# Kernel tuning notes

Hardware: AMD Instinct MI355X
Metric: run time of the kernel (lower is better)

The kernel has to match this reference:

```python
"""Hybrid decoder block: parallel head groups (Hymba-style) of an HGRN2 gated linear
recurrence and a LongNet-style mixture of causal dilated sliding-window attentions.
Each branch carries a Mamba-style SiLU gate path; no separate channel mixer.

Inputs:
  x               (BATCH, SEQ, D_MODEL)            residual stream
  norm_w          (DEPTH, D_MODEL)                 pre-mixer RMSNorm gains
  w_in            (DEPTH, D_MODEL, IN_COLS)        single combined input projection
  hgrn_lb_logits  (DEPTH + 1, HG_HEADS * HG_DK)    shared lower-bound table (HGRN)
  hg_norm_w       (DEPTH, HG_HEADS * HG_DV)        per-head RMSNorm gains of HGRN2 readout
  w_out           (DEPTH, D_MIX, D_MODEL)          single output projection
  final_norm_w    (D_MODEL,)                       final RMSNorm gain
Output: (BATCH, SEQ, D_MODEL)
"""
import jax, jax.numpy as jnp
from jax import lax
import numpy as np

D_MODEL = 1024
BATCH = 2
SEQ = 8192
DEPTH = 1

D_MIX = D_MODEL
HG_HEADS = 4
HG_DK = 128
HG_DV = 128
HG_WIDTH = HG_HEADS * HG_DV
HG_CHUNK = 64
AT_HEADS = 8
AT_HEAD_DIM = 64
AT_WIDTH = AT_HEADS * AT_HEAD_DIM
DILATED_PATTERNS = ((128, 1), (512, 4), (2048, 16))
ATT_BLOCK = 128
ROPE_THETA = 10000.0
NORM_EPS = 1e-6
IN_SPLITS = (HG_HEADS * HG_DK, HG_HEADS * HG_DK, HG_WIDTH, HG_WIDTH,
             AT_WIDTH, AT_WIDTH, AT_WIDTH, AT_WIDTH)
IN_COLS = sum(IN_SPLITS)


def rms_norm(x, w):
    xf = x.astype(jnp.float32)
    y = xf * lax.rsqrt(jnp.mean(xf * xf, axis=-1, keepdims=True) + NORM_EPS)
    return y * w.astype(jnp.float32)


def rope(x, positions):
    half = x.shape[-1] // 2
    inv_freq = 1.0 / (ROPE_THETA ** (jnp.arange(half, dtype=jnp.float32) / half))
    ang = positions.astype(jnp.float32)[:, None] * inv_freq[None, :]
    cos = jnp.cos(ang)[:, None, :]
    sin = jnp.sin(ang)[:, None, :]
    x1, x2 = x[..., :half], x[..., half:]
    return jnp.concatenate([x1 * cos - x2 * sin, x2 * cos + x1 * sin], axis=-1)


def hgrn2_mixer(q, f_logit, i, lb):
    """q, f_logit: (B,S,H,DK); i: (B,S,H,DV); lb: (H,DK) in (0,1). Returns (B,S,H,DV).
    f = lb + (1-lb) sigmoid(f_logit);  S_t = diag(f_t) S_{t-1} + (1-f_t) outer i_t;  o_t = S_t^T q_t."""
    B, S, H, DK = q.shape
    DV = i.shape[-1]
    C = HG_CHUNK
    nC = S // C
    log_f = jnp.logaddexp(jnp.log(lb), jnp.log1p(-lb) + jax.nn.log_sigmoid(f_logit))
    k = -jnp.expm1(log_f)
    q = jax.nn.silu(q)

    def chunks(t):
        return t.reshape(B, nC, C, H, t.shape[-1]).transpose(1, 0, 3, 2, 4)

    causal = (jnp.arange(C)[:, None] >= jnp.arange(C)[None, :])[:, :, None]

    def step(state, inp):
        qc, kc, vc, gc = inp
        b = jnp.cumsum(gc, axis=2)
        o_inter = jnp.einsum('bhck,bhkv->bhcv', qc * jnp.exp(b), state)
        diff = b[:, :, :, None, :] - b[:, :, None, :, :]
        decay = jnp.exp(jnp.where(causal, diff, -jnp.inf))
        scores = jnp.einsum('bhtk,bhtsk,bhsk->bhts', qc, decay, kc)
        o_intra = jnp.einsum('bhts,bhsv->bhtv', scores, vc)
        b_last = b[:, :, -1:, :]
        k_dec = kc * jnp.exp(b_last - b)
        new_state = jnp.exp(b_last[:, :, 0, :])[..., None] * state + \
            jnp.einsum('bhsk,bhsv->bhkv', k_dec, vc)
        return new_state, o_inter + o_intra

    state0 = jnp.zeros((B, H, DK, DV), jnp.float32)
    _, out = lax.scan(step, state0, (chunks(q), chunks(k), chunks(i), chunks(log_f)))
    return out.transpose(1, 0, 3, 2, 4).reshape(B, S, H, DV)


def dilated_window_attention(q, k, v, window, dilation):
    """Causal dilated sliding window: query t attends keys t, t-d, ..., t-window.
    q,k,v: (B,S,H,Dh) float32. Returns output (B,S,H,Dh) and log-denominator (B,S,H)."""
    B, S, H, Dh = q.shape
    span = window // dilation
    assert span <= ATT_BLOCK
    BLK = ATT_BLOCK
    L = S // dilation
    nb = -(-L // BLK)
    Lp = nb * BLK

    def to_sub(t):
        t = t.reshape(B, L, dilation, H, Dh).transpose(0, 2, 3, 1, 4)
        return jnp.pad(t, ((0, 0), (0, 0), (0, 0), (0, Lp - L), (0, 0)))

    def band(t):
        tp = jnp.pad(t, ((0, 0), (0, 0), (0, 0), (BLK, 0), (0, 0)))
        tp = tp.reshape(B, dilation, H, nb + 1, BLK, Dh)
        return jnp.concatenate([tp[:, :, :, :-1], tp[:, :, :, 1:]], axis=-2)

    qb = to_sub(q).reshape(B, dilation, H, nb, BLK, Dh)
    kb = band(to_sub(k))
    vb = band(to_sub(v))
    s = jnp.einsum('bdhnqc,bdhnkc->bdhnqk', qb, kb) * (Dh ** -0.5)
    qi = jnp.arange(BLK)[:, None]
    kj = jnp.arange(2 * BLK)[None, :]
    dist = qi + BLK - kj
    key_idx = jnp.arange(nb)[:, None, None] * BLK + kj[None] - BLK
    valid = (dist >= 0)[None] & (dist <= span)[None] & (key_idx >= 0)
    s = jnp.where(valid, s, -jnp.inf)
    m = jnp.max(s, axis=-1, keepdims=True)
    p = jnp.exp(s - m)
    l = jnp.sum(p, axis=-1, keepdims=True)
    o = jnp.einsum('bdhnqk,bdhnkc->bdhnqc', p, vb) / l
    lse = (m + jnp.log(l))[..., 0]
    o = o.reshape(B, dilation, H, Lp, Dh)[:, :, :, :L].transpose(0, 3, 1, 2, 4).reshape(B, S, H, Dh)
    lse = lse.reshape(B, dilation, H, Lp)[..., :L].transpose(0, 3, 1, 2).reshape(B, S, H)
    return o, lse


def setup_inputs(seed: int = 0) -> dict:
    key = jax.random.key(seed)
    ks = jax.random.split(key, 8)
    x = jax.random.normal(ks[0], (BATCH, SEQ, D_MODEL), jnp.float32)
    norm_w = 1.0 + 0.02 * jax.random.normal(ks[1], (DEPTH, D_MODEL), jnp.float32)
    w_in = jax.random.normal(ks[2], (DEPTH, D_MODEL, IN_COLS), jnp.float32) * D_MODEL ** -0.5
    hgrn_lb_logits = 0.5 * jax.random.normal(ks[3], (DEPTH + 1, HG_HEADS * HG_DK), jnp.float32)
    hg_norm_w = 1.0 + 0.02 * jax.random.normal(ks[4], (DEPTH, HG_HEADS * HG_DV), jnp.float32)
    w_out = jax.random.normal(ks[5], (DEPTH, D_MIX, D_MODEL), jnp.float32) * D_MIX ** -0.5
    final_norm_w = 1.0 + 0.02 * jax.random.normal(ks[6], (D_MODEL,), jnp.float32)
    return {"x": x, "norm_w": norm_w, "w_in": w_in, "hgrn_lb_logits": hgrn_lb_logits,
            "hg_norm_w": hg_norm_w, "w_out": w_out, "final_norm_w": final_norm_w}


def reference(x, norm_w, w_in, hgrn_lb_logits, hg_norm_w, w_out, final_norm_w):
    B, S, _ = x.shape
    positions = jnp.arange(S, dtype=jnp.int32)
    lb_table = jnp.cumsum(jax.nn.softmax(hgrn_lb_logits.astype(jnp.float32), axis=0), axis=0)
    split_points = list(np.cumsum(IN_SPLITS)[:-1])
    h = x
    for layer in range(DEPTH):
        u = rms_norm(h, norm_w[layer])
        proj = jnp.einsum('bsd,dc->bsc', u, w_in[layer].astype(jnp.float32))
        hg_q, hg_f, hg_i, hg_z, at_q, at_k, at_v, at_z = jnp.split(proj, split_points, axis=-1)

        lb = jnp.clip(lb_table[layer], 1e-6, 1.0 - 1e-6).reshape(HG_HEADS, HG_DK)
        o_hg = hgrn2_mixer(hg_q.reshape(B, S, HG_HEADS, HG_DK),
                           hg_f.reshape(B, S, HG_HEADS, HG_DK),
                           hg_i.reshape(B, S, HG_HEADS, HG_DV), lb)
        g = hg_norm_w[layer].astype(jnp.float32).reshape(HG_HEADS, HG_DV)
        o_hg = o_hg * lax.rsqrt(jnp.mean(o_hg * o_hg, axis=-1, keepdims=True) + NORM_EPS) * g
        o_hg = o_hg.reshape(B, S, HG_WIDTH) * jax.nn.silu(hg_z)

        q = rope(at_q.reshape(B, S, AT_HEADS, AT_HEAD_DIM), positions)
        k = rope(at_k.reshape(B, S, AT_HEADS, AT_HEAD_DIM), positions)
        v = at_v.reshape(B, S, AT_HEADS, AT_HEAD_DIM)
        outs, lses = [], []
        for window, dilation in DILATED_PATTERNS:
            o_i, lse_i = dilated_window_attention(q, k, v, window, dilation)
            outs.append(o_i)
            lses.append(lse_i)
        mix_w = jax.nn.softmax(jnp.stack(lses, axis=0), axis=0)[..., None]
        o_at = jnp.sum(mix_w * jnp.stack(outs, axis=0), axis=0)
        o_at = o_at.reshape(B, S, AT_WIDTH) * jax.nn.silu(at_z)

        mixed = jnp.concatenate([o_hg, o_at], axis=-1)
        y = jnp.einsum('bsc,cd->bsd', mixed, w_out[layer].astype(jnp.float32))
        h = h + y.astype(h.dtype)
    return rms_norm(h, final_norm_w).astype(x.dtype)
```

## Files before the change

kernel.hip:

```cpp
#include <hip/hip_runtime.h>
#include <cstdio>

typedef short bf16x8 __attribute__((ext_vector_type(8)));
typedef float f32x16 __attribute__((ext_vector_type(16)));
typedef __bf16 bf2_t __attribute__((ext_vector_type(2)));
typedef float f2_t __attribute__((ext_vector_type(2)));
typedef unsigned u32x4 __attribute__((ext_vector_type(4)));
typedef unsigned short u16;

#define DI __device__ __forceinline__
#define MFMA32(a, b, c) __builtin_amdgcn_mfma_f32_32x32x16_bf16((a), (b), (c), 0, 0, 0)

constexpr int NTOK = 16384, DM = 1024, SEQ = 8192;
constexpr float EPS = 1e-6f;
constexpr float LOG2E = 1.4426950408889634f;

constexpr size_t MB = 1024 * 1024;
constexpr size_t OFF_XB = 0;
constexpr size_t OFF_RS = OFF_XB + 32 * MB;
constexpr size_t OFF_WINT = OFF_RS + 65536;
constexpr size_t OFF_WOUTT = OFF_WINT + 8 * MB;
constexpr size_t OFF_ROPE = OFF_WOUTT + 2 * MB;
constexpr size_t OFF_HQ = OFF_ROPE + 2 * MB;
constexpr size_t OFF_LF = OFF_HQ + 16 * MB;
constexpr size_t OFF_VIT = OFF_LF + 32 * MB;
constexpr size_t OFF_HZ = OFF_VIT + 16 * MB;
constexpr size_t OFF_AQ = OFF_HZ + 16 * MB;
constexpr size_t OFF_AK = OFF_AQ + 16 * MB;
constexpr size_t OFF_AV = OFF_AK + 16 * MB;
constexpr size_t OFF_AZ = OFF_AV + 16 * MB;
constexpr size_t OFF_ST = OFF_AZ + 16 * MB;
constexpr size_t OFF_DEC = OFF_ST + 32 * MB;
constexpr size_t OFF_AO2 = OFF_DEC + 512 * 1024;
constexpr size_t OFF_LSE = OFF_AO2 + 16 * MB;
constexpr size_t OFF_BAR = OFF_LSE + 3 * 16384 * 8 * 4;
constexpr size_t OFF_END = OFF_BAR + 16384;

struct P {
    const float* x; const float* norm_w; const float* w_in; const float* lbl; const float* hgw; const float* w_out; const float* fw;
    float* out;
    u16* xb; float* rs; u16* winT; u16* woutT; float* rope;
    u16* hq; float* lf; u16* viT; u16* hz; u16* aq; u16* ak; u16* av; u16* az;
    u16* ST; float* dec; u16* ao0; u16* ao1; u16* ao2; float* lse; u16* mixhg;
    unsigned* bar;
    int phase_lo, phase_hi;
};

DI unsigned pack2(float a, float b) { f2_t v = {a, b}; return __builtin_bit_cast(unsigned, __builtin_convertvector(v, bf2_t)); }
DI u16 f2bf(float x) { return (u16)(pack2(x, 0.f) & 0xffffu); }
DI float bf2f(u16 v) { return __uint_as_float(((unsigned)v) << 16); }
DI float bflo(unsigned v) { return __uint_as_float(v << 16); }
DI float bfhi(unsigned v) { return __uint_as_float(v & 0xffff0000u); }
DI int crow(int reg, int h) { return (reg & 3) + 8 * (reg >> 2) + 4 * h; }
DI float silu(float v) { return v / (1.f + __expf(-v)); }
DI bf16x8 packB(const f32x16& x, int s) {
    u32x4 pk;
    pk[0] = pack2(x[8 * s + 0], x[8 * s + 1]); pk[1] = pack2(x[8 * s + 2], x[8 * s + 3]);
    pk[2] = pack2(x[8 * s + 4], x[8 * s + 5]); pk[3] = pack2(x[8 * s + 6], x[8 * s + 7]);
    return __builtin_bit_cast(bf16x8, pk);
}
DI float kfromlf(float v) { return (v > -0.02f) ? -v * (1.f + v * (0.5f + v * (1.f / 6.f))) : 1.f - __expf(v); }


#define XB_TMO      128
#define XB_XCNT(j)  (256  + 64 * (j))
#define XB_XSUB(j)  (1280 + 64 * (j))
#define XB_XGEN(j)  (2304 + 64 * (j))
#define XB_TOP      3328
#define XB_TOPGEN   3392
#define XCD_BAR_WORDS 3456
#define XB_SPIN_CAP (1u << 22)
#define LAS __attribute__((address_space(3)))
DI unsigned xb_ld(unsigned* p) { return __hip_atomic_load(p, __ATOMIC_RELAXED, __HIP_MEMORY_SCOPE_AGENT); }
DI unsigned xb_add(unsigned* p, unsigned v) { return __hip_atomic_fetch_add(p, v, __ATOMIC_RELAXED, __HIP_MEMORY_SCOPE_AGENT); }
DI unsigned xb_xcc_id() { return (unsigned)__builtin_amdgcn_s_getreg((3 << 11) | 20) & 0xFu; }
#define XB_SPIN(cond, bar) do { unsigned _sp = 0; while (cond) { __builtin_amdgcn_s_sleep(1); \
    if ((++_sp & 255u) == 0u) { if (xb_ld(&(bar)[XB_TMO])) break; if (_sp > XB_SPIN_CAP) { atomicAdd(&(bar)[XB_TMO], 1u); break; } } } } while (0)
struct XcdBarrier { unsigned* bar; unsigned x; volatile unsigned* st; };
DI XcdBarrier xcd_barrier_post(unsigned* bar, volatile unsigned* st) {
    XcdBarrier b; b.bar = bar; b.x = xb_xcc_id(); b.st = st;
    if (threadIdx.x == 0) (void)xb_add(&bar[XB_XCNT(b.x)], 1u);
    return b;
}
DI void xcd_barrier_complete(unsigned* bar, unsigned x, unsigned& nloc, unsigned& nx) {
    const unsigned G = gridDim.x * gridDim.y * gridDim.z;
    unsigned sum, cnt, mine, sp = 0u;
    for (;;) {
        sum = 0u; cnt = 0u; mine = 0u;
#pragma unroll
        for (unsigned j = 0; j < 16; ++j) { const unsigned c = xb_ld(&bar[XB_XCNT(j)]); sum += c; cnt += (c > 0u) ? 1u : 0u; mine = (j == x) ? c : mine; }
        if (sum == G) break;
        __builtin_amdgcn_s_sleep(1);
        if ((++sp & 255u) == 0u) { if (xb_ld(&bar[XB_TMO])) break; if (sp > XB_SPIN_CAP) { atomicAdd(&bar[XB_TMO], 1u); break; } }
    }
    nloc = mine > 0u ? mine : 1u; nx = cnt > 0u ? cnt : 1u;
}
DI void xcd_barrier(const XcdBarrier& b) {
    asm volatile("s_waitcnt vmcnt(0)" ::: "memory");
    __syncthreads();
    if (threadIdx.x == 0) {
        unsigned* bar = b.bar;
        __builtin_amdgcn_s_waitcnt(0);
        unsigned nloc = b.st[0], nx = b.st[1];
        if (nloc == 0u) { xcd_barrier_complete(bar, b.x, nloc, nx); b.st[0] = nloc; b.st[1] = nx; }
        const unsigned old = xb_add(&bar[XB_XSUB(b.x)], 1u);
        const unsigned gen = old / nloc;
        if (old + 1u == (gen + 1u) * nloc) {
            __builtin_amdgcn_fence(__ATOMIC_RELEASE, "agent");
            asm volatile("s_waitcnt vmcnt(0)" ::: "memory");
            const unsigned og = xb_add(&bar[XB_TOP], 1u);
            const unsigned tg = og / nx;
            if (og + 1u == (tg + 1u) * nx) xb_add(&bar[XB_TOPGEN], 1u);
            else XB_SPIN(xb_ld(&bar[XB_TOPGEN]) == tg, bar);
            __builtin_amdgcn_fence(__ATOMIC_ACQUIRE, "agent");
            xb_add(&bar[XB_XGEN(b.x)], 1u);
            asm volatile("s_waitcnt vmcnt(0)" ::: "memory");
        } else {
            XB_SPIN(xb_ld(&bar[XB_XGEN(b.x)]) == gen, bar);
            __builtin_amdgcn_fence(__ATOMIC_ACQUIRE, "agent");
            asm volatile("s_waitcnt vmcnt(0)" ::: "memory");
        }
    }
    __syncthreads();
}

DI void phase0(const P& p, char* smem) {
    const int tid = threadIdx.x, lane = tid & 63, wid = tid >> 6;
    for (int row = blockIdx.x * 4 + wid; row < NTOK; row += gridDim.x * 4) {
        const float4* xr = (const float4*)(p.x + (size_t)row * DM);
        float4 v[4]; float ss = 0.f;
#pragma unroll
        for (int i = 0; i < 4; ++i) { v[i] = xr[lane + 64 * i]; ss += v[i].x * v[i].x + v[i].y * v[i].y + v[i].z * v[i].z + v[i].w * v[i].w; }
#pragma unroll
        for (int o = 32; o >= 1; o >>= 1) ss += __shfl_xor(ss, o);
        uint2* xo = (uint2*)(p.xb + (size_t)row * DM);
#pragma unroll
        for (int i = 0; i < 4; ++i) xo[lane + 64 * i] = make_uint2(pack2(v[i].x, v[i].y), pack2(v[i].z, v[i].w));
        if (lane == 0) p.rs[row] = rsqrtf(ss * (1.f / 1024.f) + EPS);
    }
    float* tile = (float*)smem;
    for (int t = blockIdx.x; t < 1024 + 256; t += gridDim.x) {
        const float* src; u16* dst; int ncols, td, tc; bool scale;
        if (t < 1024) { src = p.w_in; dst = p.winT; ncols = 4096; td = t >> 6; tc = t & 63; scale = true; }
        else { const int t2 = t - 1024; src = p.w_out; dst = p.woutT; ncols = 1024; td = t2 >> 4; tc = t2 & 15; scale = false; }
#pragma unroll
        for (int i = 0; i < 4; ++i) {
            const int r = (tid >> 4) + 16 * i, c4 = (tid & 15) * 4;
            float4 v = *(const float4*)(src + (size_t)(td * 64 + r) * ncols + tc * 64 + c4);
            const float s = scale ? p.norm_w[td * 64 + r] : 1.f;
            tile[r * 65 + c4 + 0] = v.x * s; tile[r * 65 + c4 + 1] = v.y * s; tile[r * 65 + c4 + 2] = v.z * s; tile[r * 65 + c4 + 3] = v.w * s;
        }
        __syncthreads();
#pragma unroll
        for (int u = 0; u < 2; ++u) {
            const int g = (tid & 3) + 4 * u, c = tid >> 2;
            float e[8];
#pragma unroll
            for (int j = 0; j < 8; ++j) e[j] = tile[(g * 8 + j) * 65 + c];
            u32x4 pk; pk[0] = pack2(e[0], e[1]); pk[1] = pack2(e[2], e[3]); pk[2] = pack2(e[4], e[5]); pk[3] = pack2(e[6], e[7]);
            *(u32x4*)(dst + (size_t)(tc * 64 + c) * 1024 + td * 64 + g * 8) = pk;
        }
        __syncthreads();
    }
    for (int idx = blockIdx.x * 256 + tid; idx < SEQ * 32; idx += gridDim.x * 256) {
        const int pos = idx >> 5, j = idx & 31;
        const float inv = (float)(1.0 / exp2((double)j * (13.287712379549449 / 32.0)));
        const float ang = (float)pos * inv;
        const double rev = (double)ang * 0.15915494309189535;
        const float fr = (float)(rev - floor(rev));
        p.rope[idx] = __builtin_amdgcn_cosf(fr);
        p.rope[SEQ * 32 + idx] = __builtin_amdgcn_sinf(fr);
    }
}

template <int GRP, int G4> DI void epi_unit(const P& p, const f32x16& a0, const f32x16& a1, int cl, int rb0, int l31, float oml0, float oml1) {
    const float4 rsv = *(const float4*)(p.rs + rb0);
    float v0[4], v1[4];
    v0[0] = a0[G4 * 4 + 0] * rsv.x; v0[1] = a0[G4 * 4 + 1] * rsv.y; v0[2] = a0[G4 * 4 + 2] * rsv.z; v0[3] = a0[G4 * 4 + 3] * rsv.w;
    v1[0] = a1[G4 * 4 + 0] * rsv.x; v1[1] = a1[G4 * 4 + 1] * rsv.y; v1[2] = a1[G4 * 4 + 2] * rsv.z; v1[3] = a1[G4 * 4 + 3] * rsv.w;
    const size_t o0 = (size_t)rb0 * 512 + cl + l31;
    if (GRP == 0 || GRP == 3 || GRP == 7) {
        u16* dst = ((GRP == 0) ? p.hq : (GRP == 3 ? p.hz : p.az)) + o0;
#pragma unroll
        for (int j = 0; j < 4; ++j) { dst[j * 512] = f2bf(silu(v0[j])); dst[j * 512 + 32] = f2bf(silu(v1[j])); }
    } else if (GRP == 1) {
        float* dst = p.lf + o0;
#pragma unroll
        for (int j = 0; j < 4; ++j) {
            const float u0 = oml0 / (1.f + __expf(v0[j])), u1 = oml1 / (1.f + __expf(v1[j]));
            dst[j * 512] = log1pf(-u0); dst[j * 512 + 32] = log1pf(-u1);
        }
    } else if (GRP == 2) {
        const int b = rb0 >> 13, t = rb0 & 8191;
        *(uint2*)(p.viT + ((size_t)(b * 512 + cl + l31)) * 8192 + t) = make_uint2(pack2(v0[0], v0[1]), pack2(v0[2], v0[3]));
        *(uint2*)(p.viT + ((size_t)(b * 512 + cl + 32 + l31)) * 8192 + t) = make_uint2(pack2(v1[0], v1[1]), pack2(v1[2], v1[3]));
    } else if (GRP == 6) {
        u16* dst = p.av + o0;
#pragma unroll
        for (int j = 0; j < 4; ++j) { dst[j * 512] = f2bf(v0[j]); dst[j * 512 + 32] = f2bf(v1[j]); }
    } else {
        u16* dst = ((GRP == 4) ? p.aq : p.ak) + o0;
        const float sc = (GRP == 4) ? 0.125f : 1.f;
        const float* rp = p.rope + (rb0 & 8191) * 32 + l31;
#pragma unroll
        for (int j = 0; j < 4; ++j) {
            const float cs = rp[j * 32] * sc, sn = rp[SEQ * 32 + j * 32] * sc;
            dst[j * 512] = f2bf(v0[j] * cs - v1[j] * sn);
            dst[j * 512 + 32] = f2bf(v1[j] * cs + v0[j] * sn);
        }
    }
}
template <int GRP> DI void epi1(const P& p, const f32x16 (&acc)[4][2], int cl, int rowb, int l31, int lh) {
    float oml0 = 0.f, oml1 = 0.f;
    if (GRP == 1) {
        const float a0 = p.lbl[cl + l31], a1 = p.lbl[512 + cl + l31];
        const float b0 = p.lbl[cl + 32 + l31], b1 = p.lbl[512 + cl + 32 + l31];
        float lb0 = 1.f / (1.f + __expf(a1 - a0)), lb1 = 1.f / (1.f + __expf(b1 - b0));
        lb0 = fminf(fmaxf(lb0, 1e-6f), 1.f - 1e-6f); lb1 = fminf(fmaxf(lb1, 1e-6f), 1.f - 1e-6f);
        oml0 = 1.f - lb0; oml1 = 1.f - lb1;
    }
    const int rbl = rowb + lh * 4;
#define EPI_U(MT, G4) epi_unit<GRP, G4>(p, acc[MT][0], acc[MT][1], cl, rbl + MT * 32 + G4 * 8, l31, oml0, oml1);
#define EPI_M(MT) EPI_U(MT, 0) EPI_U(MT, 1) EPI_U(MT, 2) EPI_U(MT, 3)
    EPI_M(0) EPI_M(1) EPI_M(2) EPI_M(3)
#undef EPI_M
#undef EPI_U
}

DI void phase1(const P& p, char* smem) {
    const int tid = threadIdx.x, lane = tid & 63, wid = tid >> 6, wr = wid >> 1, wc = wid & 1;
    const int l31 = lane & 31, lh = lane >> 5;
    char* As = smem;
    char* Bs = smem + 256 * 144;
    const int c8 = tid & 7, r0 = tid >> 3;
    for (int tile = blockIdx.x; tile < 2048; tile += gridDim.x) {
        const int xcd = tile & 7, idx = (tile >> 3) & 63, rnd = tile >> 9;
        const int sid = rnd * 8 + xcd;
        const int pm = (sid & 7) * 8 + (idx & 7), pn = (sid >> 3) * 8 + (idx >> 3);
        const u16* Ag = p.xb + (size_t)pm * 256 * 1024 + (size_t)r0 * 1024 + c8 * 8;
        const u16* Bg = p.winT + (size_t)pn * 128 * 1024 + (size_t)r0 * 1024 + c8 * 8;
        f32x16 acc[4][2];
#pragma unroll
        for (int m = 0; m < 4; ++m)
#pragma unroll
            for (int n = 0; n < 2; ++n)
#pragma unroll
                for (int r = 0; r < 16; ++r) acc[m][n][r] = 0.f;
        u32x4 ra[8], rb[4];
#pragma unroll
        for (int i = 0; i < 8; ++i) ra[i] = *(const u32x4*)(Ag + (size_t)(32 * i) * 1024);
#pragma unroll
        for (int i = 0; i < 4; ++i) rb[i] = *(const u32x4*)(Bg + (size_t)(32 * i) * 1024);
        __syncthreads();
#pragma unroll
        for (int i = 0; i < 8; ++i) *(u32x4*)(As + (r0 + 32 * i) * 144 + c8 * 16) = ra[i];
#pragma unroll
        for (int i = 0; i < 4; ++i) *(u32x4*)(Bs + (r0 + 32 * i) * 144 + c8 * 16) = rb[i];
        __syncthreads();
        for (int kt = 0; kt < 16; ++kt) {
            if (kt < 15) {
#pragma unroll
                for (int i = 0; i < 8; ++i) ra[i] = *(const u32x4*)(Ag + (size_t)(32 * i) * 1024 + (kt + 1) * 64);
#pragma unroll
                for (int i = 0; i < 4; ++i) rb[i] = *(const u32x4*)(Bg + (size_t)(32 * i) * 1024 + (kt + 1) * 64);
            }
#pragma unroll
            for (int ks = 0; ks < 4; ++ks) {
                bf16x8 af[4], bfr[2];
#pragma unroll
                for (int m = 0; m < 4; ++m) af[m] = *(const bf16x8*)(As + (wr * 128 + m * 32 + l31) * 144 + (ks * 16 + lh * 8) * 2);
#pragma unroll
                for (int n = 0; n < 2; ++n) bfr[n] = *(const bf16x8*)(Bs + (wc * 64 + n * 32 + l31) * 144 + (ks * 16 + lh * 8) * 2);
#pragma unroll
                for (int m = 0; m < 4; ++m)
#pragma unroll
                    for (int n = 0; n < 2; ++n) acc[m][n] = MFMA32(af[m], bfr[n], acc[m][n]);
            }
            __syncthreads();
            if (kt < 15) {
#pragma unroll
                for (int i = 0; i < 8; ++i) *(u32x4*)(As + (r0 + 32 * i) * 144 + c8 * 16) = ra[i];
#pragma unroll
                for (int i = 0; i < 4; ++i) *(u32x4*)(Bs + (r0 + 32 * i) * 144 + c8 * 16) = rb[i];
                __syncthreads();
            }
        }
        const int grp = pn >> 2;
        const int cl = ((pn & 3) * 128) + wc * 64;
        const int rowb = pm * 256 + wr * 128;
        switch (grp) {
            case 0: epi1<0>(p, acc, cl, rowb, l31, lh); break;
            case 1: epi1<1>(p, acc, cl, rowb, l31, lh); break;
            case 2: epi1<2>(p, acc, cl, rowb, l31, lh); break;
            case 3: epi1<3>(p, acc, cl, rowb, l31, lh); break;
            case 4: epi1<4>(p, acc, cl, rowb, l31, lh); break;
            case 5: epi1<5>(p, acc, cl, rowb, l31, lh); break;
            case 6: epi1<6>(p, acc, cl, rowb, l31, lh); break;
            default: epi1<7>(p, acc, cl, rowb, l31, lh); break;
        }
    }
}

DI void pass1(const P& p, char* smem, int item) {
    const int tid = threadIdx.x, lane = tid & 63, wid = tid >> 6, l31 = lane & 31, lh = lane >> 5;
    const int bh = item >> 7, c = item & 127, b = bh >> 2, h = bh & 3;
    const size_t m0 = (size_t)b * 8192 + c * 64;
    float* tot = (float*)smem;
    char* kdT = smem + 1024;
    const int k = tid & 127, half = tid >> 7;
    const float* lfp = p.lf + (m0 + half * 32) * 512 + h * 128 + k;
    float v[32]; float T = 0.f;
#pragma unroll
    for (int i = 0; i < 32; ++i) { v[i] = lfp[(size_t)i * 512]; T += v[i]; }
    tot[half * 128 + k] = T;
    __syncthreads();
    const float other = tot[(half ^ 1) * 128 + k];
    float suf = (half == 0) ? other : 0.f;
    float kd[32];
#pragma unroll
    for (int i = 31; i >= 0; --i) { kd[i] = kfromlf(v[i]) * __expf(suf); suf += v[i]; }
#pragma unroll
    for (int q = 0; q < 4; ++q) {
        u32x4 pk;
        pk[0] = pack2(kd[8 * q + 0], kd[8 * q + 1]); pk[1] = pack2(kd[8 * q + 2], kd[8 * q + 3]);
        pk[2] = pack2(kd[8 * q + 4], kd[8 * q + 5]); pk[3] = pack2(kd[8 * q + 6], kd[8 * q + 7]);
        *(u32x4*)(kdT + k * 144 + half * 64 + q * 16) = pk;
    }
    if (half == 0) p.dec[(size_t)item * 128 + k] = __expf(T + other);
    __syncthreads();
    const u16* vrow = p.viT + ((size_t)(b * 512 + h * 128 + wid * 32 + l31)) * 8192 + c * 64;
    f32x16 acc[4];
#pragma unroll
    for (int n = 0; n < 4; ++n)
#pragma unroll
        for (int r = 0; r < 16; ++r) acc[n][r] = 0.f;
#pragma unroll
    for (int ks = 0; ks < 4; ++ks) {
        const bf16x8 a = *(const bf16x8*)(vrow + ks * 16 + lh * 8);
#pragma unroll
        for (int nt = 0; nt < 4; ++nt) {
            const bf16x8 bb = *(const bf16x8*)(kdT + (nt * 32 + l31) * 144 + (ks * 16 + lh * 8) * 2);
            acc[nt] = MFMA32(a, bb, acc[nt]);
        }
    }
    u16* so = p.ST + (size_t)item * 16384;
#pragma unroll
    for (int nt = 0; nt < 4; ++nt)
#pragma unroll
        for (int r = 0; r < 16; ++r) so[(wid * 32 + crow(r, lh)) * 128 + nt * 32 + l31] = f2bf(acc[nt][r]);
    __syncthreads();
}

DI void pass2(const P& p) {
    for (int e = blockIdx.x * 256 + threadIdx.x; e < 65536; e += gridDim.x * 256) {
        const int bh = e >> 13, rem = e & 8191, k2 = (rem & 63) * 2;
        unsigned* st = (unsigned*)p.ST + (size_t)bh * 128 * 8192 + rem;
        const float2* dc = (const float2*)(p.dec + (size_t)bh * 128 * 128 + k2);
        float r0 = 0.f, r1 = 0.f;
        for (int c0 = 0; c0 < 128; c0 += 8) {
            unsigned s[8]; float2 d[8];
#pragma unroll
            for (int j = 0; j < 8; ++j) { s[j] = st[(size_t)(c0 + j) * 8192]; d[j] = dc[(c0 + j) * 64]; }
#pragma unroll
            for (int j = 0; j < 8; ++j) {
                st[(size_t)(c0 + j) * 8192] = pack2(r0, r1);
                r0 = d[j].x * r0 + bflo(s[j]); r1 = d[j].y * r1 + bfhi(s[j]);
            }
        }
    }
}

DI void attn_item(const P& p, char* smem, int item) {
    const int tid = threadIdx.x, lane = tid & 63, wid = tid >> 6, l31 = lane & 31, lh = lane >> 5;
    const int pat = item >> 10, idx = item & 1023;
    const int dl = pat * 2, d = 1 << dl, nblk = 64 >> dl;
    const int nb = idx & (nblk - 1);
    int rest = idx >> (6 - dl);
    const int r = rest & (d - 1); rest >>= dl;
    const int hh = rest & 7, b = rest >> 3;
    char* Ks = smem;
    char* VT = smem + 256 * 144;
    const size_t tokbase = (size_t)b * 8192;
    {
        const int c8 = tid & 7, kr = tid >> 3;
#pragma unroll
        for (int i = 0; i < 8; ++i) {
            const int key = kr + 32 * i;
            const int j = nb * 128 - 128 + key;
            if (j >= 0) {
                const size_t off = (tokbase + (size_t)j * d + r) * 512 + hh * 64 + c8 * 8;
                const u32x4 kv = *(const u32x4*)(p.ak + off);
                const u32x4 vv = *(const u32x4*)(p.av + off);
                *(u32x4*)(Ks + key * 144 + c8 * 16) = kv;
#pragma unroll
                for (int e = 0; e < 4; ++e) {
                    *(u16*)(VT + (c8 * 8 + 2 * e) * 520 + key * 2) = (u16)(vv[e] & 0xffffu);
                    *(u16*)(VT + (c8 * 8 + 2 * e + 1) * 520 + key * 2) = (u16)(vv[e] >> 16);
                }
            }
        }
    }
    const int jq = nb * 128 + wid * 32 + l31;
    const size_t mq = tokbase + (size_t)jq * d + r;
    bf16x8 qf[4];
#pragma unroll
    for (int ks = 0; ks < 4; ++ks) qf[ks] = *(const bf16x8*)(p.aq + mq * 512 + hh * 64 + ks * 16 + lh * 8);
    __syncthreads();
    const int kt_lo = (nb == 0) ? 4 : 0;
    f32x16 st[5];
    float mx = -INFINITY;
#pragma unroll
    for (int i = 0; i < 5; ++i) {
        const int kt = wid + i;
        if (kt >= kt_lo) {
#pragma unroll
            for (int rr = 0; rr < 16; ++rr) st[i][rr] = 0.f;
#pragma unroll
            for (int ks = 0; ks < 4; ++ks) {
                const bf16x8 a = *(const bf16x8*)(Ks + (kt * 32 + l31) * 144 + (ks * 16 + lh * 8) * 2);
                st[i] = MFMA32(a, qf[ks], st[i]);
            }
#pragma unroll
            for (int rr = 0; rr < 16; ++rr) {
                const int dist = wid * 32 + l31 + 128 - (kt * 32 + crow(rr, lh));
                if (dist < 0 || dist > 128) st[i][rr] = -INFINITY;
                mx = fmaxf(mx, st[i][rr]);
            }
        } else {
#pragma unroll
            for (int rr = 0; rr < 16; ++rr) st[i][rr] = -INFINITY;
        }
    }
    mx = fmaxf(mx, __shfl_xor(mx, 32));
    float l = 0.f;
    const float mxs = mx * LOG2E;
#pragma unroll
    for (int i = 0; i < 5; ++i)
#pragma unroll
        for (int rr = 0; rr < 16; ++rr) { const float e = exp2f(st[i][rr] * LOG2E - mxs); st[i][rr] = e; l += e; }
    l += __shfl_xor(l, 32);
    f32x16 o[2];
#pragma unroll
    for (int dt = 0; dt < 2; ++dt)
#pragma unroll
        for (int rr = 0; rr < 16; ++rr) o[dt][rr] = 0.f;
#pragma unroll
    for (int i = 0; i < 5; ++i) {
        const int kt = wid + i;
        if (kt >= kt_lo) {
#pragma unroll
            for (int ks2 = 0; ks2 < 2; ++ks2) {
                const bf16x8 bq = packB(st[i], ks2);
#pragma unroll
                for (int dt = 0; dt < 2; ++dt) {
                    const char* ad = VT + (dt * 32 + l31) * 520 + (kt * 32 + ks2 * 16 + lh * 4) * 2;
                    const uint2 lo = *(const uint2*)ad, hi = *(const uint2*)(ad + 16);
                    u32x4 av4; av4[0] = lo.x; av4[1] = lo.y; av4[2] = hi.x; av4[3] = hi.y;
                    o[dt] = MFMA32(__builtin_bit_cast(bf16x8, av4), bq, o[dt]);
                }
            }
        }
    }
    const float inv = 1.f / l;
    u16* op = (pat == 0 ? p.ao0 : (pat == 1 ? p.ao1 : p.ao2)) + mq * 512 + hh * 64;
#pragma unroll
    for (int dt = 0; dt < 2; ++dt)
#pragma unroll
        for (int g4 = 0; g4 < 4; ++g4)
            *(uint2*)(op + dt * 32 + g4 * 8 + lh * 4) = make_uint2(pack2(o[dt][g4 * 4] * inv, o[dt][g4 * 4 + 1] * inv), pack2(o[dt][g4 * 4 + 2] * inv, o[dt][g4 * 4 + 3] * inv));
    if (lh == 0) p.lse[((size_t)pat * NTOK + mq) * 8 + hh] = mx + __logf(l);
    __syncthreads();
}

DI void pass3(const P& p, char* smem, int item) {
    const int tid = threadIdx.x, lane = tid & 63, wid = tid >> 6, l31 = lane & 31, lh = lane >> 5;
    const int bh = item >> 7, c = item & 127, b = bh >> 2, h = bh & 3;
    const size_t m0 = (size_t)b * 8192 + c * 64;
    float* tot = (float*)smem;
    float* red = (float*)(smem + 1024);
    char* Qp = smem + 2048;
    char* Qpp = Qp + 64 * 272;
    char* Kp = Qpp + 64 * 272;
    {
        const int k = tid & 127, half = tid >> 7;
        const float* lfp = p.lf + (m0 + half * 32) * 512 + h * 128 + k;
        const u16* qp = p.hq + (m0 + half * 32) * 512 + h * 128 + k;
        float v[32]; float T = 0.f;
#pragma unroll
        for (int i = 0; i < 32; ++i) { v[i] = lfp[(size_t)i * 512]; T += v[i]; }
        tot[half * 128 + k] = T;
        __syncthreads();
        const float other = tot[(half ^ 1) * 128 + k];
        const float bref = (half == 0) ? T : other;
        const float ebref = __expf(bref);
        const float sub = (half == 0) ? T : 0.f;
        float pre = 0.f;
#pragma unroll
        for (int i = 0; i < 32; ++i) {
            pre += v[i];
            const float xx = pre - sub;
            const float E1 = __expf(xx), Ei = __expf(-xx);
            const float q = bf2f(qp[(size_t)i * 512]);
            const float kk = kfromlf(v[i]);
            const int row = half * 32 + i;
            *(u16*)(Qp + row * 272 + k * 2) = f2bf(q * E1);
            *(u16*)(Qpp + row * 272 + k * 2) = f2bf(q * E1 * ebref);
            *(u16*)(Kp + row * 272 + k * 2) = f2bf(kk * Ei);
        }
    }
    __syncthreads();
    const int tt = wid & 1, vh = wid >> 1;
    f32x16 at[2];
#pragma unroll
    for (int st = 0; st < 2; ++st) {
#pragma unroll
        for (int rr = 0; rr < 16; ++rr) at[st][rr] = 0.f;
        if (st <= tt) {
#pragma unroll
            for (int ks = 0; ks < 8; ++ks) {
                const bf16x8 a = *(const bf16x8*)(Kp + (st * 32 + l31) * 272 + (ks * 16 + lh * 8) * 2);
                const bf16x8 bq = *(const bf16x8*)(Qp + (tt * 32 + l31) * 272 + (ks * 16 + lh * 8) * 2);
                at[st] = MFMA32(a, bq, at[st]);
            }
            if (st == tt) {
#pragma unroll
                for (int rr = 0; rr < 16; ++rr) if (crow(rr, lh) > l31) at[st][rr] = 0.f;
            }
        }
    }
    f32x16 o[2];
#pragma unroll
    for (int vt = 0; vt < 2; ++vt) {
#pragma unroll
        for (int rr = 0; rr < 16; ++rr) o[vt][rr] = 0.f;
        const int vrow = 64 * vh + 32 * vt + l31;
        const u16* srow = p.ST + (size_t)item * 16384 + vrow * 128;
#pragma unroll
        for (int ks = 0; ks < 8; ++ks) {
            const bf16x8 a = *(const bf16x8*)(srow + ks * 16 + lh * 8);
            const bf16x8 bq = *(const bf16x8*)(Qpp + (tt * 32 + l31) * 272 + (ks * 16 + lh * 8) * 2);
            o[vt] = MFMA32(a, bq, o[vt]);
        }
        const u16* vr = p.viT + ((size_t)(b * 512 + h * 128 + vrow)) * 8192 + c * 64;
#pragma unroll
        for (int st = 0; st < 2; ++st) {
            if (st <= tt) {
#pragma unroll
                for (int ks2 = 0; ks2 < 2; ++ks2) {
                    const uint2 lo = *(const uint2*)(vr + st * 32 + ks2 * 16 + lh * 4);
                    const uint2 hi = *(const uint2*)(vr + st * 32 + ks2 * 16 + 8 + lh * 4);
                    u32x4 av4; av4[0] = lo.x; av4[1] = lo.y; av4[2] = hi.x; av4[3] = hi.y;
                    o[vt] = MFMA32(__builtin_bit_cast(bf16x8, av4), packB(at[st], ks2), o[vt]);
                }
            }
        }
    }
    float ss = 0.f;
#pragma unroll
    for (int vt = 0; vt < 2; ++vt)
#pragma unroll
        for (int rr = 0; rr < 16; ++rr) ss += o[vt][rr] * o[vt][rr];
    ss += __shfl_xor(ss, 32);
    if (lh == 0) red[vh * 64 + tt * 32 + l31] = ss;
    __syncthreads();
    const float tot2 = red[tt * 32 + l31] + red[64 + tt * 32 + l31];
    const float rinv = rsqrtf(tot2 * (1.f / 128.f) + EPS);
    const size_t m = m0 + tt * 32 + l31;
#pragma unroll
    for (int vt = 0; vt < 2; ++vt)
#pragma unroll
        for (int g4 = 0; g4 < 4; ++g4) {
            const int vb = 64 * vh + 32 * vt + 8 * g4 + 4 * lh;
            const float4 gw = *(const float4*)(p.hgw + h * 128 + vb);
            const uint2 zz = *(const uint2*)(p.hz + m * 512 + h * 128 + vb);
            const float y0 = o[vt][g4 * 4 + 0] * rinv * gw.x * bflo(zz.x);
            const float y1 = o[vt][g4 * 4 + 1] * rinv * gw.y * bfhi(zz.x);
            const float y2 = o[vt][g4 * 4 + 2] * rinv * gw.z * bflo(zz.y);
            const float y3 = o[vt][g4 * 4 + 3] * rinv * gw.w * bfhi(zz.y);
            *(uint2*)(p.mixhg + m * 512 + h * 128 + vb) = make_uint2(pack2(y0, y1), pack2(y2, y3));
        }
    __syncthreads();
}

DI void phase5(const P& p, char* smem, int tile) {
    int tid = threadIdx.x;
    asm volatile("" : "+v"(tid));
    const int lane = tid & 63, wid = tid >> 6, l31 = lane & 31, lh = lane >> 5;
    const size_t m0 = (size_t)tile * 32;
    char* Am = smem;
    float* red = (float*)(smem + 32 * 2064);
#pragma unroll 1
    for (int i = 0; i < 8; ++i) {
        const int idx = tid + 256 * i, r = idx >> 6, ch = idx & 63;
        const size_t m = m0 + r;
        *(u32x4*)(Am + r * 2064 + ch * 16) = *(const u32x4*)(p.mixhg + m * 512 + ch * 8);
        const int hh = ch >> 3;
        const float l0 = p.lse[(size_t)m * 8 + hh], l1 = p.lse[((size_t)NTOK + m) * 8 + hh], l2 = p.lse[((size_t)2 * NTOK + m) * 8 + hh];
        const float mx = fmaxf(l0, fmaxf(l1, l2));
        float w0 = __expf(l0 - mx), w1 = __expf(l1 - mx), w2 = __expf(l2 - mx);
        const float inv = 1.f / (w0 + w1 + w2);
        w0 *= inv; w1 *= inv; w2 *= inv;
        const u32x4 a0 = *(const u32x4*)(p.ao0 + m * 512 + ch * 8), a1 = *(const u32x4*)(p.ao1 + m * 512 + ch * 8), a2 = *(const u32x4*)(p.ao2 + m * 512 + ch * 8);
        const u32x4 zz = *(const u32x4*)(p.az + m * 512 + ch * 8);
        u32x4 pk;
#pragma unroll
        for (int e = 0; e < 4; ++e) {
            const float y0 = (w0 * bflo(a0[e]) + w1 * bflo(a1[e]) + w2 * bflo(a2[e])) * bflo(zz[e]);
            const float y1 = (w0 * bfhi(a0[e]) + w1 * bfhi(a1[e]) + w2 * bfhi(a2[e])) * bfhi(zz[e]);
            pk[e] = pack2(y0, y1);
        }
        *(u32x4*)(Am + r * 2064 + 1024 + ch * 16) = pk;
    }
    __syncthreads();
    f32x16 acc[8];
#pragma unroll
    for (int mt = 0; mt < 8; ++mt)
#pragma unroll
        for (int rr = 0; rr < 16; ++rr) acc[mt][rr] = 0.f;
    const int widu = __builtin_amdgcn_readfirstlane(wid);
    const u16* wbu = p.woutT + (size_t)widu * 256 * 1024;
    const int loff = l31 * 1024 + lh * 8;
#pragma unroll
    for (int hf = 0; hf < 2; ++hf) {
        const u16* wh = wbu + hf * 4 * 32 * 1024;
        bf16x8 wa[4];
#pragma unroll
        for (int j = 0; j < 4; ++j) wa[j] = *(const bf16x8*)(wh + j * 32 * 1024 + loff);
#pragma unroll 2
        for (int ks = 0; ks < 64; ++ks) {
            bf16x8 wn[4];
            const int kn = (ks + 1 < 64) ? ks + 1 : ks;
            const u16* wk = wh + kn * 16;
#pragma unroll
            for (int j = 0; j < 4; ++j) wn[j] = *(const bf16x8*)(wk + j * 32 * 1024 + loff);
            const bf16x8 bq = *(const bf16x8*)(Am + l31 * 2064 + (ks * 16 + lh * 8) * 2);
#pragma unroll
            for (int j = 0; j < 4; ++j) acc[hf * 4 + j] = MFMA32(wa[j], bq, acc[hf * 4 + j]);
#pragma unroll
            for (int j = 0; j < 4; ++j) wa[j] = wn[j];
        }
    }
    const size_t m = m0 + l31;
    float ss = 0.f;
#pragma unroll
    for (int mt = 0; mt < 8; ++mt) {
        __builtin_amdgcn_sched_barrier(0);
#pragma unroll
        for (int g4 = 0; g4 < 4; ++g4) {
            const int n = 256 * wid + 32 * mt + 8 * g4 + 4 * lh;
            const float4 xv = *(const float4*)(p.x + m * 1024 + n);
            acc[mt][g4 * 4 + 0] += xv.x; acc[mt][g4 * 4 + 1] += xv.y; acc[mt][g4 * 4 + 2] += xv.z; acc[mt][g4 * 4 + 3] += xv.w;
#pragma unroll
            for (int j = 0; j < 4; ++j) ss = fmaf(acc[mt][g4 * 4 + j], acc[mt][g4 * 4 + j], ss);
        }
    }
    ss += __shfl_xor(ss, 32);
    if (lh == 0) red[wid * 32 + l31] = ss;
    __syncthreads();
    const float tot = red[l31] + red[32 + l31] + red[64 + l31] + red[96 + l31];
    const float rinv = rsqrtf(tot * (1.f / 1024.f) + EPS);
#pragma unroll
    for (int mt = 0; mt < 8; ++mt) {
        __builtin_amdgcn_sched_barrier(0);
#pragma unroll
        for (int g4 = 0; g4 < 4; ++g4) {
            const int n = 256 * wid + 32 * mt + 8 * g4 + 4 * lh;
            const float4 fwv = *(const float4*)(p.fw + n);
            float4 ov;
            ov.x = acc[mt][g4 * 4 + 0] * rinv * fwv.x; ov.y = acc[mt][g4 * 4 + 1] * rinv * fwv.y;
            ov.z = acc[mt][g4 * 4 + 2] * rinv * fwv.z; ov.w = acc[mt][g4 * 4 + 3] * rinv * fwv.w;
            *(float4*)(p.out + m * 1024 + n) = ov;
        }
    }
    __syncthreads();
}

constexpr int SMEM_BYTES = 256 * 144 + 64 * 520;

__global__ void __launch_bounds__(256, 2) fwd_kernel(P p) {
    __shared__ __attribute__((aligned(16))) char smem[SMEM_BYTES];
    __shared__ uint4 xb_words;
    if (threadIdx.x == 0) xb_words = make_uint4(0u, 0u, 0u, 0u);
    __syncthreads();
    const XcdBarrier gb = xcd_barrier_post(p.bar, (volatile unsigned*)&xb_words);
    phase0(p, smem);
    xcd_barrier(gb);
    phase1(p, smem);
    xcd_barrier(gb);
    for (int it = blockIdx.x; it < 1024; it += gridDim.x) pass1(p, smem, it);
    xcd_barrier(gb);
    pass2(p);
    if (gridDim.x == 512) {
        const int bi = blockIdx.x;
        const int first = (bi < 256) ? bi * 5 : 1280 + (bi - 256) * 7, cnt = (bi < 256) ? 5 : 7;
        for (int i = 0; i < cnt; ++i) attn_item(p, smem, first + i);
    } else {
        for (int it = blockIdx.x; it < 3072; it += gridDim.x) attn_item(p, smem, it);
    }
    xcd_barrier(gb);
    for (int it = blockIdx.x; it < 1024; it += gridDim.x) pass3(p, smem, it);
    xcd_barrier(gb);
    for (int it = blockIdx.x; it < 512; it += gridDim.x) phase5(p, smem, it);
}

extern "C" void kernel_launch(void* const* d_in, const int* in_sizes, int n_in, void* d_out, int out_size, void* d_ws, size_t ws_size, hipStream_t stream) {
    static int grid_blocks = 0;
    if (!grid_blocks) {
        int dev = 0, cus = 0, per_cu = 0;
        (void)hipGetDevice(&dev);
        (void)hipDeviceGetAttribute(&cus, hipDeviceAttributeMultiprocessorCount, dev);
        (void)hipOccupancyMaxActiveBlocksPerMultiprocessor(&per_cu, fwd_kernel, 256, 0);
        if (per_cu > 2) per_cu = 2;
        if (per_cu < 1) per_cu = 1;
        grid_blocks = cus * per_cu;
    }
    char* ws = (char*)d_ws;
    P p{};
    p.x = (const float*)d_in[0]; p.norm_w = (const float*)d_in[1]; p.w_in = (const float*)d_in[2]; p.lbl = (const float*)d_in[3];
    p.hgw = (const float*)d_in[4]; p.w_out = (const float*)d_in[5]; p.fw = (const float*)d_in[6];
    p.out = (float*)d_out;
    p.xb = (u16*)(ws + OFF_XB); p.rs = (float*)(ws + OFF_RS); p.winT = (u16*)(ws + OFF_WINT); p.woutT = (u16*)(ws + OFF_WOUTT); p.rope = (float*)(ws + OFF_ROPE);
    p.hq = (u16*)(ws + OFF_HQ); p.lf = (float*)(ws + OFF_LF); p.viT = (u16*)(ws + OFF_VIT); p.hz = (u16*)(ws + OFF_HZ);
    p.aq = (u16*)(ws + OFF_AQ); p.ak = (u16*)(ws + OFF_AK); p.av = (u16*)(ws + OFF_AV); p.az = (u16*)(ws + OFF_AZ);
    p.ST = (u16*)(ws + OFF_ST); p.dec = (float*)(ws + OFF_DEC);
    p.ao0 = (u16*)(ws + OFF_XB); p.ao1 = (u16*)(ws + OFF_XB + 16 * MB); p.ao2 = (u16*)(ws + OFF_AO2);
    p.lse = (float*)(ws + OFF_LSE); p.mixhg = (u16*)(ws + OFF_AQ);
    p.bar = (unsigned*)(ws + OFF_BAR);
    p.phase_lo = 0; p.phase_hi = 5;
    (void)hipMemsetAsync(ws + OFF_BAR, 0, 16384, stream);
    void* args[] = {&p};
    hipError_t e = hipLaunchCooperativeKernel((void*)fwd_kernel, dim3(grid_blocks), dim3(256), args, 0, stream);
    if (e != hipSuccess) fprintf(stderr, "cooperative launch failed: %s (grid %d)\n", hipGetErrorString(e), grid_blocks);
}
```

Baseline: 601.9 us.

## Restructure input and output projections as shared tiled GEMM with staged epilogues

Factors the tiled MFMA GEMM into a shared core. Most input-projection groups now use an operand-swapped layout, so each epilogue stages bf16 results in LDS and writes coalesced 16-byte rows. The final output projection, which previously held the whole row per block, becomes a 256x128 tiled GEMM whose RMSNorm row sums are reduced across tiles with global atomics and a per-row-panel spin counter. The attention combine step moves into the preceding phase. Workspace pointers become computed accessors to save kernel-argument registers. This trades better GEMM data reuse and coalescing for extra atomics and an intra-phase spin wait that relies on all 8 column tiles of a panel being co-resident.

```diff
diff --git a/kernel.hip b/kernel.hip
--- a/kernel.hip
+++ b/kernel.hip
@@ -34,16 +34,36 @@
 constexpr size_t OFF_AO2 = OFF_DEC + 512 * 1024;
 constexpr size_t OFF_LSE = OFF_AO2 + 16 * MB;
 constexpr size_t OFF_BAR = OFF_LSE + 3 * 16384 * 8 * 4;
-constexpr size_t OFF_END = OFF_BAR + 16384;
+constexpr size_t OFF_ROWSS = OFF_BAR + 16384;
+constexpr size_t OFF_PCNT = OFF_ROWSS + 65536;
+constexpr size_t OFF_END = OFF_PCNT + 1024;
 
 struct P {
     const float* x; const float* norm_w; const float* w_in; const float* lbl; const float* hgw; const float* w_out; const float* fw;
-    float* out;
-    u16* xb; float* rs; u16* winT; u16* woutT; float* rope;
-    u16* hq; float* lf; u16* viT; u16* hz; u16* aq; u16* ak; u16* av; u16* az;
-    u16* ST; float* dec; u16* ao0; u16* ao1; u16* ao2; float* lse; u16* mixhg;
-    unsigned* bar;
-    int phase_lo, phase_hi;
+    float* out; char* ws;
+    DI u16* xb() const { return (u16*)(ws + OFF_XB); }
+    DI float* rs() const { return (float*)(ws + OFF_RS); }
+    DI u16* winT() const { return (u16*)(ws + OFF_WINT); }
+    DI u16* woutT() const { return (u16*)(ws + OFF_WOUTT); }
+    DI float* rope() const { return (float*)(ws + OFF_ROPE); }
+    DI u16* hq() const { return (u16*)(ws + OFF_HQ); }
+    DI float* lf() const { return (float*)(ws + OFF_LF); }
+    DI u16* viT() const { return (u16*)(ws + OFF_VIT); }
+    DI u16* hz() const { return (u16*)(ws + OFF_HZ); }
+    DI u16* aq() const { return (u16*)(ws + OFF_AQ); }
+    DI u16* ak() const { return (u16*)(ws + OFF_AK); }
+    DI u16* av() const { return (u16*)(ws + OFF_AV); }
+    DI u16* az() const { return (u16*)(ws + OFF_AZ); }
+    DI u16* ST() const { return (u16*)(ws + OFF_ST); }
+    DI float* dec() const { return (float*)(ws + OFF_DEC); }
+    DI u16* ao0() const { return (u16*)(ws + OFF_XB); }
+    DI u16* ao1() const { return (u16*)(ws + OFF_XB + 16 * MB); }
+    DI u16* ao2() const { return (u16*)(ws + OFF_AO2); }
+    DI float* lse() const { return (float*)(ws + OFF_LSE); }
+    DI u16* mixed() const { return (u16*)(ws + OFF_AQ); }
+    DI float* rowss() const { return (float*)(ws + OFF_ROWSS); }
+    DI unsigned* pcnt() const { return (unsigned*)(ws + OFF_PCNT); }
+    DI unsigned* bar() const { return (unsigned*)(ws + OFF_BAR); }
 };
 
 DI unsigned pack2(float a, float b) { f2_t v = {a, b}; return __builtin_bit_cast(unsigned, __builtin_convertvector(v, bf2_t)); }
@@ -125,7 +145,9 @@
 }
 
 DI void phase0(const P& p, char* smem) {
-    const int tid = threadIdx.x, lane = tid & 63, wid = tid >> 6;
+    int tid = threadIdx.x;
+    asm volatile("" : "+v"(tid));
+    const int lane = tid & 63, wid = tid >> 6;
     for (int row = blockIdx.x * 4 + wid; row < NTOK; row += gridDim.x * 4) {
         const float4* xr = (const float4*)(p.x + (size_t)row * DM);
         float4 v[4]; float ss = 0.f;
@@ -133,16 +155,16 @@
         for (int i = 0; i < 4; ++i) { v[i] = xr[lane + 64 * i]; ss += v[i].x * v[i].x + v[i].y * v[i].y + v[i].z * v[i].z + v[i].w * v[i].w; }
 #pragma unroll
         for (int o = 32; o >= 1; o >>= 1) ss += __shfl_xor(ss, o);
-        uint2* xo = (uint2*)(p.xb + (size_t)row * DM);
+        uint2* xo = (uint2*)(p.xb() + (size_t)row * DM);
 #pragma unroll
         for (int i = 0; i < 4; ++i) xo[lane + 64 * i] = make_uint2(pack2(v[i].x, v[i].y), pack2(v[i].z, v[i].w));
-        if (lane == 0) p.rs[row] = rsqrtf(ss * (1.f / 1024.f) + EPS);
+        if (lane == 0) p.rs()[row] = rsqrtf(ss * (1.f / 1024.f) + EPS);
     }
     float* tile = (float*)smem;
     for (int t = blockIdx.x; t < 1024 + 256; t += gridDim.x) {
         const float* src; u16* dst; int ncols, td, tc; bool scale;
-        if (t < 1024) { src = p.w_in; dst = p.winT; ncols = 4096; td = t >> 6; tc = t & 63; scale = true; }
-        else { const int t2 = t - 1024; src = p.w_out; dst = p.woutT; ncols = 1024; td = t2 >> 4; tc = t2 & 15; scale = false; }
+        if (t < 1024) { src = p.w_in; dst = p.winT(); ncols = 4096; td = t >> 6; tc = t & 63; scale = true; }
+        else { const int t2 = t - 1024; src = p.w_out; dst = p.woutT(); ncols = 1024; td = t2 >> 4; tc = t2 & 15; scale = false; }
 #pragma unroll
         for (int i = 0; i < 4; ++i) {
             const int r = (tid >> 4) + 16 * i, c4 = (tid & 15) * 4;
@@ -168,23 +190,23 @@
         const float ang = (float)pos * inv;
         const double rev = (double)ang * 0.15915494309189535;
         const float fr = (float)(rev - floor(rev));
-        p.rope[idx] = __builtin_amdgcn_cosf(fr);
-        p.rope[SEQ * 32 + idx] = __builtin_amdgcn_sinf(fr);
+        p.rope()[idx] = __builtin_amdgcn_cosf(fr);
+        p.rope()[SEQ * 32 + idx] = __builtin_amdgcn_sinf(fr);
     }
 }
 
 template <int GRP, int G4> DI void epi_unit(const P& p, const f32x16& a0, const f32x16& a1, int cl, int rb0, int l31, float oml0, float oml1) {
-    const float4 rsv = *(const float4*)(p.rs + rb0);
+    const float4 rsv = *(const float4*)(p.rs() + rb0);
     float v0[4], v1[4];
     v0[0] = a0[G4 * 4 + 0] * rsv.x; v0[1] = a0[G4 * 4 + 1] * rsv.y; v0[2] = a0[G4 * 4 + 2] * rsv.z; v0[3] = a0[G4 * 4 + 3] * rsv.w;
     v1[0] = a1[G4 * 4 + 0] * rsv.x; v1[1] = a1[G4 * 4 + 1] * rsv.y; v1[2] = a1[G4 * 4 + 2] * rsv.z; v1[3] = a1[G4 * 4 + 3] * rsv.w;
     const size_t o0 = (size_t)rb0 * 512 + cl + l31;
     if (GRP == 0 || GRP == 3 || GRP == 7) {
-        u16* dst = ((GRP == 0) ? p.hq : (GRP == 3 ? p.hz : p.az)) + o0;
+        u16* dst = ((GRP == 0) ? p.hq() : (GRP == 3 ? p.hz() : p.az())) + o0;
 #pragma unroll
         for (int j = 0; j < 4; ++j) { dst[j * 512] = f2bf(silu(v0[j])); dst[j * 512 + 32] = f2bf(silu(v1[j])); }
     } else if (GRP == 1) {
-        float* dst = p.lf + o0;
+        float* dst = p.lf() + o0;
 #pragma unroll
         for (int j = 0; j < 4; ++j) {
             const float u0 = oml0 / (1.f + __expf(v0[j])), u1 = oml1 / (1.f + __expf(v1[j]));
@@ -192,16 +214,16 @@
         }
     } else if (GRP == 2) {
         const int b = rb0 >> 13, t = rb0 & 8191;
-        *(uint2*)(p.viT + ((size_t)(b * 512 + cl + l31)) * 8192 + t) = make_uint2(pack2(v0[0], v0[1]), pack2(v0[2], v0[3]));
-        *(uint2*)(p.viT + ((size_t)(b * 512 + cl + 32 + l31)) * 8192 + t) = make_uint2(pack2(v1[0], v1[1]), pack2(v1[2], v1[3]));
+        *(uint2*)(p.viT() + ((size_t)(b * 512 + cl + l31)) * 8192 + t) = make_uint2(pack2(v0[0], v0[1]), pack2(v0[2], v0[3]));
+        *(uint2*)(p.viT() + ((size_t)(b * 512 + cl + 32 + l31)) * 8192 + t) = make_uint2(pack2(v1[0], v1[1]), pack2(v1[2], v1[3]));
     } else if (GRP == 6) {
-        u16* dst = p.av + o0;
+        u16* dst = p.av() + o0;
 #pragma unroll
         for (int j = 0; j < 4; ++j) { dst[j * 512] = f2bf(v0[j]); dst[j * 512 + 32] = f2bf(v1[j]); }
     } else {
-        u16* dst = ((GRP == 4) ? p.aq : p.ak) + o0;
+        u16* dst = ((GRP == 4) ? p.aq() : p.ak()) + o0;
         const float sc = (GRP == 4) ? 0.125f : 1.f;
-        const float* rp = p.rope + (rb0 & 8191) * 32 + l31;
+        const float* rp = p.rope() + (rb0 & 8191) * 32 + l31;
 #pragma unroll
         for (int j = 0; j < 4; ++j) {
             const float cs = rp[j * 32] * sc, sn = rp[SEQ * 32 + j * 32] * sc;
@@ -227,88 +249,164 @@
 #undef EPI_U
 }
 
-DI void phase1(const P& p, char* smem) {
-    const int tid = threadIdx.x, lane = tid & 63, wid = tid >> 6, wr = wid >> 1, wc = wid & 1;
-    const int l31 = lane & 31, lh = lane >> 5;
+template <int GRP> DI void epiT(const P& p, const f32x16 (&acc)[4][2], char* smem, int cl, int rowb, int wid, int lane, int l31, int lh) {
+    char* wreg = smem + wid * (128 * 144);
+#pragma unroll
+    for (int m = 0; m < 4; ++m) {
+        const int row = rowb + m * 32 + l31;
+        const float rs = p.rs()[row];
+#pragma unroll
+        for (int g4 = 0; g4 < 4; ++g4) {
+            __builtin_amdgcn_sched_barrier(0);
+            const int j0 = g4 * 8 + lh * 4;
+            float v0[4], v1[4];
+#pragma unroll
+            for (int j = 0; j < 4; ++j) { v0[j] = acc[m][0][g4 * 4 + j] * rs; v1[j] = acc[m][1][g4 * 4 + j] * rs; }
+            if (GRP == 1) {
+                const float4 a0 = *(const float4*)(p.lbl + cl + j0), a1 = *(const float4*)(p.lbl + 512 + cl + j0);
+                const float4 b0 = *(const float4*)(p.lbl + cl + 32 + j0), b1 = *(const float4*)(p.lbl + 512 + cl + 32 + j0);
+                const float la0[4] = {a0.x, a0.y, a0.z, a0.w}, la1[4] = {a1.x, a1.y, a1.z, a1.w}, lb0[4] = {b0.x, b0.y, b0.z, b0.w}, lb1[4] = {b1.x, b1.y, b1.z, b1.w};
+                float o0[4], o1[4];
+#pragma unroll
+                for (int j = 0; j < 4; ++j) {
+                    float l0 = 1.f / (1.f + __expf(la1[j] - la0[j])), l1 = 1.f / (1.f + __expf(lb1[j] - lb0[j]));
+                    l0 = fminf(fmaxf(l0, 1e-6f), 1.f - 1e-6f); l1 = fminf(fmaxf(l1, 1e-6f), 1.f - 1e-6f);
+                    o0[j] = log1pf(-(1.f - l0) / (1.f + __expf(v0[j])));
+                    o1[j] = log1pf(-(1.f - l1) / (1.f + __expf(v1[j])));
+                }
+                float* dst = p.lf() + (size_t)row * 512 + cl + j0;
+                *(float4*)dst = make_float4(o0[0], o0[1], o0[2], o0[3]);
+                *(float4*)(dst + 32) = make_float4(o1[0], o1[1], o1[2], o1[3]);
+            } else {
+                float o0[4], o1[4];
+                if (GRP == 0 || GRP == 3 || GRP == 7) {
+#pragma unroll
+                    for (int j = 0; j < 4; ++j) { o0[j] = silu(v0[j]); o1[j] = silu(v1[j]); }
+                } else if (GRP == 6) {
+#pragma unroll
+                    for (int j = 0; j < 4; ++j) { o0[j] = v0[j]; o1[j] = v1[j]; }
+                } else {
+                    const float sc = (GRP == 4) ? 0.125f : 1.f;
+                    const float4 c4 = *(const float4*)(p.rope() + (row & 8191) * 32 + j0), s4 = *(const float4*)(p.rope() + SEQ * 32 + (row & 8191) * 32 + j0);
+                    const float cs[4] = {c4.x, c4.y, c4.z, c4.w}, sn[4] = {s4.x, s4.y, s4.z, s4.w};
+#pragma unroll
+                    for (int j = 0; j < 4; ++j) { o0[j] = (v0[j] * cs[j] - v1[j] * sn[j]) * sc; o1[j] = (v1[j] * cs[j] + v0[j] * sn[j]) * sc; }
+                }
+                *(uint2*)(wreg + (m * 32 + l31) * 144 + j0 * 2) = make_uint2(pack2(o0[0], o0[1]), pack2(o0[2], o0[3]));
+                *(uint2*)(wreg + (m * 32 + l31) * 144 + (32 + j0) * 2) = make_uint2(pack2(o1[0], o1[1]), pack2(o1[2], o1[3]));
+            }
+        }
+    }
+    if (GRP != 1) {
+        __syncthreads();
+        u16* dst = (GRP == 0) ? p.hq() : (GRP == 3) ? p.hz() : (GRP == 4) ? p.aq() : (GRP == 5) ? p.ak() : (GRP == 6) ? p.av() : p.az();
+        const int ch = lane & 7, r8 = lane >> 3;
+#pragma unroll 4
+        for (int i = 0; i < 16; ++i) {
+            const int r = r8 + 8 * i;
+            const u32x4 v = *(const u32x4*)(wreg + r * 144 + ch * 16);
+            *(u32x4*)(dst + (size_t)(rowb + r) * 512 + cl + ch * 8) = v;
+        }
+    }
+}
+
+template <bool SWAP> DI void gemm_core(const u16* Apanel, const u16* Bpanel, char* smem, f32x16 (&acc)[4][2], int tid, int wr, int wc, int l31, int lh) {
     char* As = smem;
     char* Bs = smem + 256 * 144;
     const int c8 = tid & 7, r0 = tid >> 3;
+    const unsigned toff = (unsigned)(r0 * 1024 + c8 * 8) * 2u;
+    const char* Ag = (const char*)Apanel;
+    const char* Bg = (const char*)Bpanel;
+#pragma unroll
+    for (int m = 0; m < 4; ++m)
+#pragma unroll
+        for (int n = 0; n < 2; ++n)
+#pragma unroll
+            for (int r = 0; r < 16; ++r) acc[m][n][r] = 0.f;
+    u32x4 ra[8], rb[4];
+#pragma unroll
+    for (int i = 0; i < 8; ++i) ra[i] = *(const u32x4*)(Ag + (size_t)(32 * i) * 2048 + toff);
+#pragma unroll
+    for (int i = 0; i < 4; ++i) rb[i] = *(const u32x4*)(Bg + (size_t)(32 * i) * 2048 + toff);
+    __syncthreads();
+#pragma unroll
+    for (int i = 0; i < 8; ++i) *(u32x4*)(As + (r0 + 32 * i) * 144 + c8 * 16) = ra[i];
+#pragma unroll
+    for (int i = 0; i < 4; ++i) *(u32x4*)(Bs + (r0 + 32 * i) * 144 + c8 * 16) = rb[i];
+    __syncthreads();
+    for (int kt = 0; kt < 16; ++kt) {
+        if (kt < 15) {
+#pragma unroll
+            for (int i = 0; i < 8; ++i) ra[i] = *(const u32x4*)(Ag + (size_t)(32 * i) * 2048 + (kt + 1) * 128 + toff);
+#pragma unroll
+            for (int i = 0; i < 4; ++i) rb[i] = *(const u32x4*)(Bg + (size_t)(32 * i) * 2048 + (kt + 1) * 128 + toff);
+        }
+#pragma unroll
+        for (int ks = 0; ks < 4; ++ks) {
+            bf16x8 af[4], bfr[2];
+#pragma unroll
+            for (int m = 0; m < 4; ++m) af[m] = *(const bf16x8*)(As + (wr * 128 + m * 32 + l31) * 144 + (ks * 16 + lh * 8) * 2);
+#pragma unroll
+            for (int n = 0; n < 2; ++n) bfr[n] = *(const bf16x8*)(Bs + (wc * 64 + n * 32 + l31) * 144 + (ks * 16 + lh * 8) * 2);
+#pragma unroll
+            for (int m = 0; m < 4; ++m)
+#pragma unroll
+                for (int n = 0; n < 2; ++n) acc[m][n] = SWAP ? MFMA32(bfr[n], af[m], acc[m][n]) : MFMA32(af[m], bfr[n], acc[m][n]);
+        }
+        __syncthreads();
+        if (kt < 15) {
+#pragma unroll
+            for (int i = 0; i < 8; ++i) *(u32x4*)(As + (r0 + 32 * i) * 144 + c8 * 16) = ra[i];
+#pragma unroll
+            for (int i = 0; i < 4; ++i) *(u32x4*)(Bs + (r0 + 32 * i) * 144 + c8 * 16) = rb[i];
+            __syncthreads();
+        }
+    }
+}
+
+DI void phase1(const P& p, char* smem) {
     for (int tile = blockIdx.x; tile < 2048; tile += gridDim.x) {
+        int tid = threadIdx.x;
+        asm volatile("" : "+v"(tid));
+        const int lane = tid & 63, wid = __builtin_amdgcn_readfirstlane(tid >> 6), wr = wid >> 1, wc = wid & 1;
+        const int l31 = lane & 31, lh = lane >> 5;
         const int xcd = tile & 7, idx = (tile >> 3) & 63, rnd = tile >> 9;
         const int sid = rnd * 8 + xcd;
         const int pm = (sid & 7) * 8 + (idx & 7), pn = (sid >> 3) * 8 + (idx >> 3);
-        const u16* Ag = p.xb + (size_t)pm * 256 * 1024 + (size_t)r0 * 1024 + c8 * 8;
-        const u16* Bg = p.winT + (size_t)pn * 128 * 1024 + (size_t)r0 * 1024 + c8 * 8;
         f32x16 acc[4][2];
-#pragma unroll
-        for (int m = 0; m < 4; ++m)
-#pragma unroll
-            for (int n = 0; n < 2; ++n)
-#pragma unroll
-                for (int r = 0; r < 16; ++r) acc[m][n][r] = 0.f;
-        u32x4 ra[8], rb[4];
-#pragma unroll
-        for (int i = 0; i < 8; ++i) ra[i] = *(const u32x4*)(Ag + (size_t)(32 * i) * 1024);
-#pragma unroll
-        for (int i = 0; i < 4; ++i) rb[i] = *(const u32x4*)(Bg + (size_t)(32 * i) * 1024);
-        __syncthreads();
-#pragma unroll
-        for (int i = 0; i < 8; ++i) *(u32x4*)(As + (r0 + 32 * i) * 144 + c8 * 16) = ra[i];
-#pragma unroll
-        for (int i = 0; i < 4; ++i) *(u32x4*)(Bs + (r0 + 32 * i) * 144 + c8 * 16) = rb[i];
-        __syncthreads();
-        for (int kt = 0; kt < 16; ++kt) {
-            if (kt < 15) {
-#pragma unroll
-                for (int i = 0; i < 8; ++i) ra[i] = *(const u32x4*)(Ag + (size_t)(32 * i) * 1024 + (kt + 1) * 64);
-#pragma unroll
-                for (int i = 0; i < 4; ++i) rb[i] = *(const u32x4*)(Bg + (size_t)(32 * i) * 1024 + (kt + 1) * 64);
-            }
-#pragma unroll
-            for (int ks = 0; ks < 4; ++ks) {
-                bf16x8 af[4], bfr[2];
-#pragma unroll
-                for (int m = 0; m < 4; ++m) af[m] = *(const bf16x8*)(As + (wr * 128 + m * 32 + l31) * 144 + (ks * 16 + lh * 8) * 2);
-#pragma unroll
-                for (int n = 0; n < 2; ++n) bfr[n] = *(const bf16x8*)(Bs + (wc * 64 + n * 32 + l31) * 144 + (ks * 16 + lh * 8) * 2);
-#pragma unroll
-                for (int m = 0; m < 4; ++m)
-#pragma unroll
-                    for (int n = 0; n < 2; ++n) acc[m][n] = MFMA32(af[m], bfr[n], acc[m][n]);
-            }
-            __syncthreads();
-            if (kt < 15) {
-#pragma unroll
-                for (int i = 0; i < 8; ++i) *(u32x4*)(As + (r0 + 32 * i) * 144 + c8 * 16) = ra[i];
-#pragma unroll
-                for (int i = 0; i < 4; ++i) *(u32x4*)(Bs + (r0 + 32 * i) * 144 + c8 * 16) = rb[i];
-                __syncthreads();
-            }
-        }
         const int grp = pn >> 2;
         const int cl = ((pn & 3) * 128) + wc * 64;
         const int rowb = pm * 256 + wr * 128;
-        switch (grp) {
-            case 0: epi1<0>(p, acc, cl, rowb, l31, lh); break;
-            case 1: epi1<1>(p, acc, cl, rowb, l31, lh); break;
-            case 2: epi1<2>(p, acc, cl, rowb, l31, lh); break;
-            case 3: epi1<3>(p, acc, cl, rowb, l31, lh); break;
-            case 4: epi1<4>(p, acc, cl, rowb, l31, lh); break;
-            case 5: epi1<5>(p, acc, cl, rowb, l31, lh); break;
-            case 6: epi1<6>(p, acc, cl, rowb, l31, lh); break;
-            default: epi1<7>(p, acc, cl, rowb, l31, lh); break;
+        const u16* Ap = p.xb() + (size_t)pm * 256 * 1024;
+        const u16* Bp = p.winT() + (size_t)pn * 128 * 1024;
+        if (grp == 2) {
+            gemm_core<false>(Ap, Bp, smem, acc, tid, wr, wc, l31, lh);
+            epi1<2>(p, acc, cl, rowb, l31, lh);
+        } else {
+            gemm_core<true>(Ap, Bp, smem, acc, tid, wr, wc, l31, lh);
+            switch (grp) {
+                case 0: epiT<0>(p, acc, smem, cl, rowb, wid, lane, l31, lh); break;
+                case 1: epiT<1>(p, acc, smem, cl, rowb, wid, lane, l31, lh); break;
+                case 3: epiT<3>(p, acc, smem, cl, rowb, wid, lane, l31, lh); break;
+                case 4: epiT<4>(p, acc, smem, cl, rowb, wid, lane, l31, lh); break;
+                case 5: epiT<5>(p, acc, smem, cl, rowb, wid, lane, l31, lh); break;
+                case 6: epiT<6>(p, acc, smem, cl, rowb, wid, lane, l31, lh); break;
+                default: epiT<7>(p, acc, smem, cl, rowb, wid, lane, l31, lh); break;
+            }
         }
     }
 }
 
 DI void pass1(const P& p, char* smem, int item) {
-    const int tid = threadIdx.x, lane = tid & 63, wid = tid >> 6, l31 = lane & 31, lh = lane >> 5;
+    int tid = threadIdx.x;
+    asm volatile("" : "+v"(tid));
+    const int lane = tid & 63, wid = tid >> 6, l31 = lane & 31, lh = lane >> 5;
     const int bh = item >> 7, c = item & 127, b = bh >> 2, h = bh & 3;
     const size_t m0 = (size_t)b * 8192 + c * 64;
     float* tot = (float*)smem;
     char* kdT = smem + 1024;
     const int k = tid & 127, half = tid >> 7;
-    const float* lfp = p.lf + (m0 + half * 32) * 512 + h * 128 + k;
+    const float* lfp = p.lf() + (m0 + half * 32) * 512 + h * 128 + k;
     float v[32]; float T = 0.f;
 #pragma unroll
     for (int i = 0; i < 32; ++i) { v[i] = lfp[(size_t)i * 512]; T += v[i]; }
@@ -326,9 +424,9 @@
         pk[2] = pack2(kd[8 * q + 4], kd[8 * q + 5]); pk[3] = pack2(kd[8 * q + 6], kd[8 * q + 7]);
         *(u32x4*)(kdT + k * 144 + half * 64 + q * 16) = pk;
     }
-    if (half == 0) p.dec[(size_t)item * 128 + k] = __expf(T + other);
-    __syncthreads();
-    const u16* vrow = p.viT + ((size_t)(b * 512 + h * 128 + wid * 32 + l31)) * 8192 + c * 64;
+    if (half == 0) p.dec()[(size_t)item * 128 + k] = __expf(T + other);
+    __syncthreads();
+    const u16* vrow = p.viT() + ((size_t)(b * 512 + h * 128 + wid * 32 + l31)) * 8192 + c * 64;
     f32x16 acc[4];
 #pragma unroll
     for (int n = 0; n < 4; ++n)
@@ -343,7 +441,7 @@
             acc[nt] = MFMA32(a, bb, acc[nt]);
         }
     }
-    u16* so = p.ST + (size_t)item * 16384;
+    u16* so = p.ST() + (size_t)item * 16384;
 #pragma unroll
     for (int nt = 0; nt < 4; ++nt)
 #pragma unroll
@@ -352,10 +450,12 @@
 }
 
 DI void pass2(const P& p) {
-    for (int e = blockIdx.x * 256 + threadIdx.x; e < 65536; e += gridDim.x * 256) {
+    int tid = threadIdx.x;
+    asm volatile("" : "+v"(tid));
+    for (int e = blockIdx.x * 256 + tid; e < 65536; e += gridDim.x * 256) {
         const int bh = e >> 13, rem = e & 8191, k2 = (rem & 63) * 2;
-        unsigned* st = (unsigned*)p.ST + (size_t)bh * 128 * 8192 + rem;
-        const float2* dc = (const float2*)(p.dec + (size_t)bh * 128 * 128 + k2);
+        unsigned* st = (unsigned*)p.ST() + (size_t)bh * 128 * 8192 + rem;
+        const float2* dc = (const float2*)(p.dec() + (size_t)bh * 128 * 128 + k2);
         float r0 = 0.f, r1 = 0.f;
         for (int c0 = 0; c0 < 128; c0 += 8) {
             unsigned s[8]; float2 d[8];
@@ -371,7 +471,9 @@
 }
 
 DI void attn_item(const P& p, char* smem, int item) {
-    const int tid = threadIdx.x, lane = tid & 63, wid = tid >> 6, l31 = lane & 31, lh = lane >> 5;
+    int tid = threadIdx.x;
+    asm volatile("" : "+v"(tid));
+    const int lane = tid & 63, wid = tid >> 6, l31 = lane & 31, lh = lane >> 5;
     const int pat = item >> 10, idx = item & 1023;
     const int dl = pat * 2, d = 1 << dl, nblk = 64 >> dl;
     const int nb = idx & (nblk - 1);
@@ -389,8 +491,8 @@
             const int j = nb * 128 - 128 + key;
             if (j >= 0) {
                 const size_t off = (tokbase + (size_t)j * d + r) * 512 + hh * 64 + c8 * 8;
-                const u32x4 kv = *(const u32x4*)(p.ak + off);
-                const u32x4 vv = *(const u32x4*)(p.av + off);
+                const u32x4 kv = *(const u32x4*)(p.ak() + off);
+                const u32x4 vv = *(const u32x4*)(p.av() + off);
                 *(u32x4*)(Ks + key * 144 + c8 * 16) = kv;
 #pragma unroll
                 for (int e = 0; e < 4; ++e) {
@@ -404,7 +506,7 @@
     const size_t mq = tokbase + (size_t)jq * d + r;
     bf16x8 qf[4];
 #pragma unroll
-    for (int ks = 0; ks < 4; ++ks) qf[ks] = *(const bf16x8*)(p.aq + mq * 512 + hh * 64 + ks * 16 + lh * 8);
+    for (int ks = 0; ks < 4; ++ks) qf[ks] = *(const bf16x8*)(p.aq() + mq * 512 + hh * 64 + ks * 16 + lh * 8);
     __syncthreads();
     const int kt_lo = (nb == 0) ? 4 : 0;
     f32x16 st[5];
@@ -462,18 +564,20 @@
         }
     }
     const float inv = 1.f / l;
-    u16* op = (pat == 0 ? p.ao0 : (pat == 1 ? p.ao1 : p.ao2)) + mq * 512 + hh * 64;
+    u16* op = (pat == 0 ? p.ao0() : (pat == 1 ? p.ao1() : p.ao2())) + mq * 512 + hh * 64;
 #pragma unroll
     for (int dt = 0; dt < 2; ++dt)
 #pragma unroll
         for (int g4 = 0; g4 < 4; ++g4)
             *(uint2*)(op + dt * 32 + g4 * 8 + lh * 4) = make_uint2(pack2(o[dt][g4 * 4] * inv, o[dt][g4 * 4 + 1] * inv), pack2(o[dt][g4 * 4 + 2] * inv, o[dt][g4 * 4 + 3] * inv));
-    if (lh == 0) p.lse[((size_t)pat * NTOK + mq) * 8 + hh] = mx + __logf(l);
+    if (lh == 0) p.lse()[((size_t)pat * NTOK + mq) * 8 + hh] = mx + __logf(l);
     __syncthreads();
 }
 
 DI void pass3(const P& p, char* smem, int item) {
-    const int tid = threadIdx.x, lane = tid & 63, wid = tid >> 6, l31 = lane & 31, lh = lane >> 5;
+    int tid = threadIdx.x;
+    asm volatile("" : "+v"(tid));
+    const int lane = tid & 63, wid = tid >> 6, l31 = lane & 31, lh = lane >> 5;
     const int bh = item >> 7, c = item & 127, b = bh >> 2, h = bh & 3;
     const size_t m0 = (size_t)b * 8192 + c * 64;
     float* tot = (float*)smem;
@@ -483,8 +587,8 @@
     char* Kp = Qpp + 64 * 272;
     {
         const int k = tid & 127, half = tid >> 7;
-        const float* lfp = p.lf + (m0 + half * 32) * 512 + h * 128 + k;
-        const u16* qp = p.hq + (m0 + half * 32) * 512 + h * 128 + k;
+        const float* lfp = p.lf() + (m0 + half * 32) * 512 + h * 128 + k;
+        const u16* qp = p.hq() + (m0 + half * 32) * 512 + h * 128 + k;
         float v[32]; float T = 0.f;
 #pragma unroll
         for (int i = 0; i < 32; ++i) { v[i] = lfp[(size_t)i * 512]; T += v[i]; }
@@ -534,14 +638,14 @@
 #pragma unroll
         for (int rr = 0; rr < 16; ++rr) o[vt][rr] = 0.f;
         const int vrow = 64 * vh + 32 * vt + l31;
-        const u16* srow = p.ST + (size_t)item * 16384 + vrow * 128;
+        const u16* srow = p.ST() + (size_t)item * 16384 + vrow * 128;
 #pragma unroll
         for (int ks = 0; ks < 8; ++ks) {
             const bf16x8 a = *(const bf16x8*)(srow + ks * 16 + lh * 8);
             const bf16x8 bq = *(const bf16x8*)(Qpp + (tt * 32 + l31) * 272 + (ks * 16 + lh * 8) * 2);
             o[vt] = MFMA32(a, bq, o[vt]);
         }
-        const u16* vr = p.viT + ((size_t)(b * 512 + h * 128 + vrow)) * 8192 + c * 64;
+        const u16* vr = p.viT() + ((size_t)(b * 512 + h * 128 + vrow)) * 8192 + c * 64;
 #pragma unroll
         for (int st = 0; st < 2; ++st) {
             if (st <= tt) {
@@ -572,36 +676,28 @@
         for (int g4 = 0; g4 < 4; ++g4) {
             const int vb = 64 * vh + 32 * vt + 8 * g4 + 4 * lh;
             const float4 gw = *(const float4*)(p.hgw + h * 128 + vb);
-            const uint2 zz = *(const uint2*)(p.hz + m * 512 + h * 128 + vb);
+            const uint2 zz = *(const uint2*)(p.hz() + m * 512 + h * 128 + vb);
             const float y0 = o[vt][g4 * 4 + 0] * rinv * gw.x * bflo(zz.x);
             const float y1 = o[vt][g4 * 4 + 1] * rinv * gw.y * bfhi(zz.x);
             const float y2 = o[vt][g4 * 4 + 2] * rinv * gw.z * bflo(zz.y);
             const float y3 = o[vt][g4 * 4 + 3] * rinv * gw.w * bfhi(zz.y);
-            *(uint2*)(p.mixhg + m * 512 + h * 128 + vb) = make_uint2(pack2(y0, y1), pack2(y2, y3));
-        }
-    __syncthreads();
-}
-
-DI void phase5(const P& p, char* smem, int tile) {
+            *(uint2*)(p.mixed() + m * 1024 + h * 128 + vb) = make_uint2(pack2(y0, y1), pack2(y2, y3));
+        }
+    __syncthreads();
+}
+
+DI void combine_items(const P& p) {
     int tid = threadIdx.x;
     asm volatile("" : "+v"(tid));
-    const int lane = tid & 63, wid = tid >> 6, l31 = lane & 31, lh = lane >> 5;
-    const size_t m0 = (size_t)tile * 32;
-    char* Am = smem;
-    float* red = (float*)(smem + 32 * 2064);
-#pragma unroll 1
-    for (int i = 0; i < 8; ++i) {
-        const int idx = tid + 256 * i, r = idx >> 6, ch = idx & 63;
-        const size_t m = m0 + r;
-        *(u32x4*)(Am + r * 2064 + ch * 16) = *(const u32x4*)(p.mixhg + m * 512 + ch * 8);
-        const int hh = ch >> 3;
-        const float l0 = p.lse[(size_t)m * 8 + hh], l1 = p.lse[((size_t)NTOK + m) * 8 + hh], l2 = p.lse[((size_t)2 * NTOK + m) * 8 + hh];
+    for (int idx = blockIdx.x * 256 + tid; idx < NTOK * 64; idx += gridDim.x * 256) {
+        const size_t m = (size_t)(idx >> 6); const int ch = idx & 63, hh = ch >> 3;
+        const float l0 = p.lse()[m * 8 + hh], l1 = p.lse()[((size_t)NTOK + m) * 8 + hh], l2 = p.lse()[((size_t)2 * NTOK + m) * 8 + hh];
         const float mx = fmaxf(l0, fmaxf(l1, l2));
         float w0 = __expf(l0 - mx), w1 = __expf(l1 - mx), w2 = __expf(l2 - mx);
         const float inv = 1.f / (w0 + w1 + w2);
         w0 *= inv; w1 *= inv; w2 *= inv;
-        const u32x4 a0 = *(const u32x4*)(p.ao0 + m * 512 + ch * 8), a1 = *(const u32x4*)(p.ao1 + m * 512 + ch * 8), a2 = *(const u32x4*)(p.ao2 + m * 512 + ch * 8);
-        const u32x4 zz = *(const u32x4*)(p.az + m * 512 + ch * 8);
+        const u32x4 a0 = *(const u32x4*)(p.ao0() + m * 512 + ch * 8), a1 = *(const u32x4*)(p.ao1() + m * 512 + ch * 8), a2 = *(const u32x4*)(p.ao2() + m * 512 + ch * 8);
+        const u32x4 zz = *(const u32x4*)(p.az() + m * 512 + ch * 8);
         u32x4 pk;
 #pragma unroll
         for (int e = 0; e < 4; ++e) {
@@ -609,80 +705,83 @@
             const float y1 = (w0 * bfhi(a0[e]) + w1 * bfhi(a1[e]) + w2 * bfhi(a2[e])) * bfhi(zz[e]);
             pk[e] = pack2(y0, y1);
         }
-        *(u32x4*)(Am + r * 2064 + 1024 + ch * 16) = pk;
-    }
-    __syncthreads();
-    f32x16 acc[8];
-#pragma unroll
-    for (int mt = 0; mt < 8; ++mt)
-#pragma unroll
-        for (int rr = 0; rr < 16; ++rr) acc[mt][rr] = 0.f;
-    const int widu = __builtin_amdgcn_readfirstlane(wid);
-    const u16* wbu = p.woutT + (size_t)widu * 256 * 1024;
-    const int loff = l31 * 1024 + lh * 8;
-#pragma unroll
-    for (int hf = 0; hf < 2; ++hf) {
-        const u16* wh = wbu + hf * 4 * 32 * 1024;
-        bf16x8 wa[4];
-#pragma unroll
-        for (int j = 0; j < 4; ++j) wa[j] = *(const bf16x8*)(wh + j * 32 * 1024 + loff);
-#pragma unroll 2
-        for (int ks = 0; ks < 64; ++ks) {
-            bf16x8 wn[4];
-            const int kn = (ks + 1 < 64) ? ks + 1 : ks;
-            const u16* wk = wh + kn * 16;
-#pragma unroll
-            for (int j = 0; j < 4; ++j) wn[j] = *(const bf16x8*)(wk + j * 32 * 1024 + loff);
-            const bf16x8 bq = *(const bf16x8*)(Am + l31 * 2064 + (ks * 16 + lh * 8) * 2);
-#pragma unroll
-            for (int j = 0; j < 4; ++j) acc[hf * 4 + j] = MFMA32(wa[j], bq, acc[hf * 4 + j]);
-#pragma unroll
-            for (int j = 0; j < 4; ++j) wa[j] = wn[j];
-        }
-    }
-    const size_t m = m0 + l31;
-    float ss = 0.f;
-#pragma unroll
-    for (int mt = 0; mt < 8; ++mt) {
-        __builtin_amdgcn_sched_barrier(0);
+        *(u32x4*)(p.mixed() + m * 1024 + 512 + ch * 8) = pk;
+    }
+}
+
+DI float rowsum32(float v) {
+    v += __shfl_xor(v, 1); v += __shfl_xor(v, 2); v += __shfl_xor(v, 4); v += __shfl_xor(v, 8); v += __shfl_xor(v, 16);
+    return v;
+}
+DI void phase5(const P& p, char* smem, int tile) {
+    int tid = threadIdx.x;
+    asm volatile("" : "+v"(tid));
+    const int lane = tid & 63, wid = __builtin_amdgcn_readfirstlane(tid >> 6), wr = wid >> 1, wc = wid & 1, l31 = lane & 31, lh = lane >> 5;
+    const int pm = (tile & 7) + 8 * (tile >> 6), pn = (tile >> 3) & 7;
+    f32x16 acc[4][2];
+    gemm_core<false>(p.mixed() + (size_t)pm * 256 * 1024, p.woutT() + (size_t)pn * 128 * 1024, smem, acc, tid, wr, wc, l31, lh);
+    float* red = (float*)smem;
+    float* rinvs = (float*)(smem + 2048);
+    const int loff = lh * 4 * 1024 + l31;
+    const size_t ubase = ((size_t)pm * 256 + wr * 128) * 1024 + pn * 128 + wc * 64;
+#pragma unroll
+    for (int m = 0; m < 4; ++m) {
 #pragma unroll
         for (int g4 = 0; g4 < 4; ++g4) {
-            const int n = 256 * wid + 32 * mt + 8 * g4 + 4 * lh;
-            const float4 xv = *(const float4*)(p.x + m * 1024 + n);
-            acc[mt][g4 * 4 + 0] += xv.x; acc[mt][g4 * 4 + 1] += xv.y; acc[mt][g4 * 4 + 2] += xv.z; acc[mt][g4 * 4 + 3] += xv.w;
-#pragma unroll
-            for (int j = 0; j < 4; ++j) ss = fmaf(acc[mt][g4 * 4 + j], acc[mt][g4 * 4 + j], ss);
-        }
-    }
-    ss += __shfl_xor(ss, 32);
-    if (lh == 0) red[wid * 32 + l31] = ss;
-    __syncthreads();
-    const float tot = red[l31] + red[32 + l31] + red[64 + l31] + red[96 + l31];
-    const float rinv = rsqrtf(tot * (1.f / 1024.f) + EPS);
-#pragma unroll
-    for (int mt = 0; mt < 8; ++mt) {
-        __builtin_amdgcn_sched_barrier(0);
+            __builtin_amdgcn_sched_barrier(0);
+#pragma unroll
+            for (int j = 0; j < 4; ++j) {
+                const int r = g4 * 4 + j;
+                const float* xp = p.x + ubase + (size_t)(m * 32 + g4 * 8 + j) * 1024;
+                acc[m][0][r] += xp[loff]; acc[m][1][r] += xp[loff + 32];
+                const float part = rowsum32(fmaf(acc[m][0][r], acc[m][0][r], acc[m][1][r] * acc[m][1][r]));
+                if (l31 == 0) red[wc * 256 + wr * 128 + m * 32 + crow(r, lh)] = part;
+            }
+        }
+    }
+    __syncthreads();
+    (void)__hip_atomic_fetch_add(p.rowss() + pm * 256 + tid, red[tid] + red[256 + tid], __ATOMIC_RELAXED, __HIP_MEMORY_SCOPE_AGENT);
+    __threadfence();
+    __syncthreads();
+    if (tid == 0) {
+        (void)__hip_atomic_fetch_add(p.pcnt() + pm, 1u, __ATOMIC_RELAXED, __HIP_MEMORY_SCOPE_AGENT);
+        unsigned sp = 0;
+        while (__hip_atomic_load(p.pcnt() + pm, __ATOMIC_RELAXED, __HIP_MEMORY_SCOPE_AGENT) < 8u) { __builtin_amdgcn_s_sleep(2); if (++sp > (1u << 22)) break; }
+        __builtin_amdgcn_fence(__ATOMIC_ACQUIRE, "agent");
+    }
+    __syncthreads();
+    {
+        const float tot = __hip_atomic_load(p.rowss() + pm * 256 + tid, __ATOMIC_RELAXED, __HIP_MEMORY_SCOPE_AGENT);
+        rinvs[tid] = rsqrtf(tot * (1.f / 1024.f) + EPS);
+    }
+    __syncthreads();
+    const float fw0 = p.fw[pn * 128 + wc * 64 + l31], fw1 = p.fw[pn * 128 + wc * 64 + l31 + 32];
+#pragma unroll
+    for (int m = 0; m < 4; ++m) {
 #pragma unroll
         for (int g4 = 0; g4 < 4; ++g4) {
-            const int n = 256 * wid + 32 * mt + 8 * g4 + 4 * lh;
-            const float4 fwv = *(const float4*)(p.fw + n);
-            float4 ov;
-            ov.x = acc[mt][g4 * 4 + 0] * rinv * fwv.x; ov.y = acc[mt][g4 * 4 + 1] * rinv * fwv.y;
-            ov.z = acc[mt][g4 * 4 + 2] * rinv * fwv.z; ov.w = acc[mt][g4 * 4 + 3] * rinv * fwv.w;
-            *(float4*)(p.out + m * 1024 + n) = ov;
-        }
-    }
-    __syncthreads();
-}
-
-constexpr int SMEM_BYTES = 256 * 144 + 64 * 520;
+            __builtin_amdgcn_sched_barrier(0);
+            const float4 rv = *(const float4*)(rinvs + wr * 128 + m * 32 + g4 * 8 + lh * 4);
+            const float rva[4] = {rv.x, rv.y, rv.z, rv.w};
+#pragma unroll
+            for (int j = 0; j < 4; ++j) {
+                float* op = p.out + ubase + (size_t)(m * 32 + g4 * 8 + j) * 1024;
+                op[loff] = acc[m][0][g4 * 4 + j] * rva[j] * fw0;
+                op[loff + 32] = acc[m][1][g4 * 4 + j] * rva[j] * fw1;
+            }
+        }
+    }
+    __syncthreads();
+}
+
+constexpr int SMEM_BYTES = 4 * 128 * 144;
 
 __global__ void __launch_bounds__(256, 2) fwd_kernel(P p) {
     __shared__ __attribute__((aligned(16))) char smem[SMEM_BYTES];
     __shared__ uint4 xb_words;
     if (threadIdx.x == 0) xb_words = make_uint4(0u, 0u, 0u, 0u);
     __syncthreads();
-    const XcdBarrier gb = xcd_barrier_post(p.bar, (volatile unsigned*)&xb_words);
+    const XcdBarrier gb = xcd_barrier_post(p.bar(), (volatile unsigned*)&xb_words);
     phase0(p, smem);
     xcd_barrier(gb);
     phase1(p, smem);
@@ -699,6 +798,7 @@
     }
     xcd_barrier(gb);
     for (int it = blockIdx.x; it < 1024; it += gridDim.x) pass3(p, smem, it);
+    combine_items(p);
     xcd_barrier(gb);
     for (int it = blockIdx.x; it < 512; it += gridDim.x) phase5(p, smem, it);
 }
@@ -719,15 +819,8 @@
     p.x = (const float*)d_in[0]; p.norm_w = (const float*)d_in[1]; p.w_in = (const float*)d_in[2]; p.lbl = (const float*)d_in[3];
     p.hgw = (const float*)d_in[4]; p.w_out = (const float*)d_in[5]; p.fw = (const float*)d_in[6];
     p.out = (float*)d_out;
-    p.xb = (u16*)(ws + OFF_XB); p.rs = (float*)(ws + OFF_RS); p.winT = (u16*)(ws + OFF_WINT); p.woutT = (u16*)(ws + OFF_WOUTT); p.rope = (float*)(ws + OFF_ROPE);
-    p.hq = (u16*)(ws + OFF_HQ); p.lf = (float*)(ws + OFF_LF); p.viT = (u16*)(ws + OFF_VIT); p.hz = (u16*)(ws + OFF_HZ);
-    p.aq = (u16*)(ws + OFF_AQ); p.ak = (u16*)(ws + OFF_AK); p.av = (u16*)(ws + OFF_AV); p.az = (u16*)(ws + OFF_AZ);
-    p.ST = (u16*)(ws + OFF_ST); p.dec = (float*)(ws + OFF_DEC);
-    p.ao0 = (u16*)(ws + OFF_XB); p.ao1 = (u16*)(ws + OFF_XB + 16 * MB); p.ao2 = (u16*)(ws + OFF_AO2);
-    p.lse = (float*)(ws + OFF_LSE); p.mixhg = (u16*)(ws + OFF_AQ);
-    p.bar = (unsigned*)(ws + OFF_BAR);
-    p.phase_lo = 0; p.phase_hi = 5;
-    (void)hipMemsetAsync(ws + OFF_BAR, 0, 16384, stream);
+    p.ws = ws;
+    (void)hipMemsetAsync(ws + OFF_BAR, 0, OFF_END - OFF_BAR, stream);
     void* args[] = {&p};
     hipError_t e = hipLaunchCooperativeKernel((void*)fwd_kernel, dim3(grid_blocks), dim3(256), args, 0, stream);
     if (e != hipSuccess) fprintf(stderr, "cooperative launch failed: %s (grid %d)\n", hipGetErrorString(e), grid_blocks);
```

Result: no change. 592.3 us (-1.6%).
